# Kernel tuning notes

Measured on AMD Instinct MI355X. Metric: run time of the kernel, lower is better.

Reference implementation:

```python
"""Hybrid parallel-branch backbone (4 layers) for a diffusion / flow-matching generator.

Inputs:
  x      (BATCH, SEQ, D_MODEL)     noisy latent tokens on a (SEQ // GRID_W, GRID_W) grid
  c      (BATCH, D_MODEL)          timestep + pooled-condition vector (adaLN source for latents)
  ctx    (BATCH, CTX_LEN, D_MODEL) context prefix tokens (no grid, no position)
  c_ctx  (D_MODEL,)                learned constant modulation vector for context tokens
  per-layer weights stacked on a leading DEPTH axis
Output:
  (BATCH, SEQ, D_MODEL) latent stream after DEPTH layers and a final RMSNorm.

Each layer: adaLN-modulated RMSNorm -> one combined input projection feeding four parallel
token mixers (A windowed GQA + sink, B 2-D neighbourhood attention, C bidirectional RG-LRU,
D short gated conv) -> per-branch projection to D_MODEL, per-channel sigmoid gates, sum, one
output projection -> gated residual; then adaLN-modulated RMSNorm -> SwiGLU -> gated residual.
Context tokens share all layer weights, are modulated by c_ctx and read only context tokens.
"""
import jax, jax.numpy as jnp
from jax import lax
import numpy as np

D_MODEL = 2048
BATCH = 1
SEQ = 8192
DEPTH = 4

GRID_W = 64
CTX_LEN = 256
EPS = 1e-6
N_MOD = 6
N_BRANCH = 4
BRANCH_W = D_MODEL // 4
A_HEADS = 8
A_KV_HEADS = 2
A_HEAD_DIM = BRANCH_W // A_HEADS
A_WINDOW = 128
A_BLOCK = 128
ROPE_THETA = 10000.0
B_HEADS = 8
B_HEAD_DIM = BRANCH_W // B_HEADS
NB_ROWS = 8
NB_COLS = 16
C_WIDTH = BRANCH_W
C_BLOCKS = 4
C_BLOCK_W = C_WIDTH // C_BLOCKS
C_CONV = 4
C_POW = 8.0
D_WIDTH = BRANCH_W
D_CONV = 3
FFN_HIDDEN = -(-(8 * D_MODEL) // (3 * 256)) * 256
COL_SIZES = (A_HEADS * A_HEAD_DIM, A_KV_HEADS * A_HEAD_DIM, A_KV_HEADS * A_HEAD_DIM,
             BRANCH_W, BRANCH_W, BRANCH_W,
             C_WIDTH, C_WIDTH,
             D_WIDTH, D_WIDTH, D_WIDTH,
             N_BRANCH * D_MODEL)
IN_COLS = sum(COL_SIZES)


F32 = jnp.float32


def _rmsnorm(x, g):
    x32 = x.astype(F32)
    y = x32 * lax.rsqrt(jnp.mean(x32 * x32, axis=-1, keepdims=True) + EPS)
    return y.astype(x.dtype) * g


def _modulate(xn, shift, scale):
    return xn * (1 + scale) + shift


def _split_cols(z):
    return jnp.split(z, np.cumsum(COL_SIZES)[:-1].tolist(), axis=-1)


def _heads(z, n, d):
    return z.reshape(z.shape[0], z.shape[1], n, d)


def _rope_1d(x, pos):
    half = x.shape[-1] // 2
    freqs = ROPE_THETA ** (-jnp.arange(half, dtype=F32) / half)
    ang = pos.astype(F32)[:, None] * freqs[None, :]
    cos = jnp.cos(ang)[None, :, None, :]
    sin = jnp.sin(ang)[None, :, None, :]
    x32 = x.astype(F32)
    x1, x2 = x32[..., :half], x32[..., half:]
    return jnp.concatenate([x1 * cos - x2 * sin, x1 * sin + x2 * cos], axis=-1).astype(x.dtype)


def _rope_2d(x, row, col):
    d = x.shape[-1] // 2
    return jnp.concatenate([_rope_1d(x[..., :d], row), _rope_1d(x[..., d:], col)], axis=-1)


def _dwconv(x, w, left):
    K, T = w.shape[0], x.shape[1]
    xp = jnp.pad(x, ((0, 0), (left, K - 1 - left), (0, 0)))
    out = xp[:, 0:T] * w[0]
    for j in range(1, K):
        out = out + xp[:, j:j + T] * w[j]
    return out


def _window_gqa(q, k, v, qc, kc, vc, sink, with_ctx):
    bsz, seq = q.shape[0], q.shape[1]
    nb = seq // A_BLOCK
    grp = A_HEADS // A_KV_HEADS
    scale = A_HEAD_DIM ** -0.5
    qb = q.reshape(bsz, nb, A_BLOCK, A_KV_HEADS, grp, A_HEAD_DIM)

    def band(t):
        tp = jnp.pad(t, ((0, 0), (A_BLOCK, A_BLOCK), (0, 0), (0, 0)))
        tp = tp.reshape(bsz, nb + 2, A_BLOCK, A_KV_HEADS, A_HEAD_DIM)
        return jnp.concatenate([tp[:, :-2], tp[:, 1:-1], tp[:, 2:]], axis=2)

    kb, vb = band(k), band(v)
    qpos = jnp.arange(seq).reshape(nb, A_BLOCK)
    kpos = (jnp.arange(nb) * A_BLOCK - A_BLOCK)[:, None] + jnp.arange(3 * A_BLOCK)[None, :]
    mask = ((jnp.abs(qpos[:, :, None] - kpos[:, None, :]) <= A_WINDOW)
            & (kpos >= 0)[:, None, :] & (kpos < seq)[:, None, :])
    s_loc = jnp.einsum('bnqhgd,bnkhd->bnhgqk', qb, kb).astype(F32) * scale
    s_loc = jnp.where(mask[None, :, None, None], s_loc, -jnp.inf)
    s_ctx = jnp.einsum('bnqhgd,blhd->bnhgql', qb, kc).astype(F32) * scale
    sink_g = sink.astype(F32).reshape(A_KV_HEADS, grp)
    s_sink = jnp.broadcast_to(sink_g[None, None, :, :, None, None], s_loc.shape[:-1] + (1,))
    p = jax.nn.softmax(jnp.concatenate([s_loc, s_ctx, s_sink], axis=-1), axis=-1).astype(v.dtype)
    nk, nc = 3 * A_BLOCK, kc.shape[1]
    o = (jnp.einsum('bnhgqk,bnkhd->bnqhgd', p[..., :nk], vb)
         + jnp.einsum('bnhgql,blhd->bnqhgd', p[..., nk:nk + nc], vc))
    o = o.reshape(bsz, seq, A_HEADS * A_HEAD_DIM)
    if not with_ctx:
        return o, None
    L = qc.shape[1]
    qcg = qc.reshape(bsz, L, A_KV_HEADS, grp, A_HEAD_DIM)
    sc = jnp.einsum('blhgd,bmhd->bhglm', qcg, kc).astype(F32) * scale
    sc_sink = jnp.broadcast_to(sink_g[None, :, :, None, None], sc.shape[:-1] + (1,))
    pc = jax.nn.softmax(jnp.concatenate([sc, sc_sink], axis=-1), axis=-1).astype(vc.dtype)
    oc = jnp.einsum('bhglm,bmhd->blhgd', pc[..., :L], vc).reshape(bsz, L, A_HEADS * A_HEAD_DIM)
    return o, oc


def _neighbourhood_attn(q, k, v, qc, kc, vc, rel_bias, with_ctx):
    bsz, seq = q.shape[0], q.shape[1]
    rows = seq // GRID_W
    wr = min(NB_ROWS, rows)
    scale = B_HEAD_DIM ** -0.5
    r = jnp.arange(rows)
    row_idx = jnp.clip(r - wr // 2, 0, rows - wr)[:, None] + jnp.arange(wr)[None, :]
    cq = jnp.arange(GRID_W)
    cstart = jnp.clip(cq - NB_COLS // 2, 0, GRID_W - NB_COLS)
    col_ok = (cq[None, :] >= cstart[:, None]) & (cq[None, :] < cstart[:, None] + NB_COLS)
    dr = row_idx - r[:, None] + NB_ROWS - 1
    dc = jnp.clip(cq[None, :] - cq[:, None] + NB_COLS - 1, 0, 2 * NB_COLS - 2)
    bias = rel_bias.astype(F32)[:, dr[:, None, :, None], dc[None, :, None, :]]
    q5 = q.reshape(bsz, rows, GRID_W, B_HEADS, B_HEAD_DIM)

    def gather_rows(t):
        return t.reshape(bsz, rows, GRID_W, B_HEADS, B_HEAD_DIM)[:, row_idx]

    k6, v6 = gather_rows(k), gather_rows(v)
    s_loc = jnp.einsum('brqhd,brikhd->bhrqik', q5, k6).astype(F32) * scale + bias[None]
    s_loc = jnp.where(col_ok[:, None, :], s_loc, -jnp.inf).reshape(bsz, B_HEADS, rows, GRID_W, wr * GRID_W)
    s_ctx = jnp.einsum('brqhd,blhd->bhrql', q5, kc).astype(F32) * scale
    p = jax.nn.softmax(jnp.concatenate([s_loc, s_ctx], axis=-1), axis=-1).astype(v.dtype)
    nk = wr * GRID_W
    p_loc = p[..., :nk].reshape(bsz, B_HEADS, rows, GRID_W, wr, GRID_W)
    o = (jnp.einsum('bhrqik,brikhd->brqhd', p_loc, v6)
         + jnp.einsum('bhrql,blhd->brqhd', p[..., nk:], vc))
    o = o.reshape(bsz, seq, B_HEADS * B_HEAD_DIM)
    if not with_ctx:
        return o, None
    L = qc.shape[1]
    sc = jnp.einsum('blhd,bmhd->bhlm', qc, kc).astype(F32) * scale
    pc = jax.nn.softmax(sc, axis=-1).astype(vc.dtype)
    oc = jnp.einsum('bhlm,bmhd->blhd', pc, vc).reshape(bsz, L, B_HEADS * B_HEAD_DIM)
    return o, oc


def _rglru_gates(u, w_a, b_a, w_x, b_x, lam):
    bsz, T, _ = u.shape
    u32 = u.astype(F32)
    ub = u32.reshape(bsz, T, C_BLOCKS, C_BLOCK_W)
    r = jax.nn.sigmoid(jnp.einsum('btnc,ncd->btnd', ub, w_a.astype(F32)).reshape(bsz, T, C_WIDTH) + b_a.astype(F32))
    i = jax.nn.sigmoid(jnp.einsum('btnc,ncd->btnd', ub, w_x.astype(F32)).reshape(bsz, T, C_WIDTH) + b_x.astype(F32))
    log_a = -C_POW * r * jax.nn.softplus(-lam.astype(F32))
    return jnp.exp(log_a), jnp.sqrt(-jnp.expm1(2.0 * log_a)) * (i * u32)


def _linear_scan(a, b, h0, reverse):
    def combine(e1, e2):
        return e1[0] * e2[0], e2[0] * e1[1] + e2[1]
    acum, bcum = lax.associative_scan(combine, (a, b), axis=1, reverse=reverse)
    return acum * h0[:, None, :] + bcum


def _rglru_bidir(xr, xrc, conv_w, conv_b, w_a, b_a, w_x, b_x, lam, with_ctx):
    u = _dwconv(xr, conv_w, C_CONV // 2) + conv_b
    uc = _dwconv(xrc, conv_w, C_CONV // 2) + conv_b
    lat, ctxs = [], []
    for d in range(2):
        rev = d == 1
        ac, bc = _rglru_gates(uc, w_a[d], b_a[d], w_x[d], b_x[d], lam[d])
        sc = _linear_scan(ac, bc, jnp.zeros_like(bc[:, 0]), rev)
        h0 = sc[:, 0] if rev else sc[:, -1]
        a, b = _rglru_gates(u, w_a[d], b_a[d], w_x[d], b_x[d], lam[d])
        lat.append(_linear_scan(a, b, h0, rev))
        ctxs.append(sc)
    h_lat = (lat[0] + lat[1]).astype(xr.dtype)
    h_ctx = (ctxs[0] + ctxs[1]).astype(xrc.dtype) if with_ctx else None
    return h_lat, h_ctx


def _merge(branches, gate_logits, b_gate, w_branch, w_out):
    g = jax.nn.sigmoid(gate_logits.reshape(gate_logits.shape[:-1] + (N_BRANCH, D_MODEL)) + b_gate)
    merged = g[..., 0, :] * (branches[0] @ w_branch[0])
    for k in range(1, N_BRANCH):
        merged = merged + g[..., k, :] * (branches[k] @ w_branch[k])
    return merged @ w_out


def _token_mixers(h, hc, row, col, w_in, b_gate, a_sink, nb_bias, c_conv_w, c_conv_b,
                  c_w_a, c_b_a, c_w_x, c_b_x, c_lam, d_conv_w, w_branch, w_out, with_ctx):
    qa, ka, va, qb, kb, vb, xr, gr, xd, bd, cd, gt = _split_cols(h @ w_in)
    qac, kac, vac, qbc, kbc, vbc, xrc, grc, xdc, bdc, cdc, gtc = _split_cols(hc @ w_in)
    ya, yac = _window_gqa(_rope_2d(_heads(qa, A_HEADS, A_HEAD_DIM), row, col),
                          _rope_2d(_heads(ka, A_KV_HEADS, A_HEAD_DIM), row, col),
                          _heads(va, A_KV_HEADS, A_HEAD_DIM),
                          _heads(qac, A_HEADS, A_HEAD_DIM), _heads(kac, A_KV_HEADS, A_HEAD_DIM),
                          _heads(vac, A_KV_HEADS, A_HEAD_DIM), a_sink, with_ctx)
    yb, ybc = _neighbourhood_attn(_heads(qb, B_HEADS, B_HEAD_DIM), _heads(kb, B_HEADS, B_HEAD_DIM),
                                  _heads(vb, B_HEADS, B_HEAD_DIM), _heads(qbc, B_HEADS, B_HEAD_DIM),
                                  _heads(kbc, B_HEADS, B_HEAD_DIM), _heads(vbc, B_HEADS, B_HEAD_DIM),
                                  nb_bias, with_ctx)
    hr, hrc = _rglru_bidir(xr, xrc, c_conv_w, c_conv_b, c_w_a, c_b_a, c_w_x, c_b_x, c_lam, with_ctx)
    yr = hr * jax.nn.gelu(gr)
    yd = bd * _dwconv(cd * xd, d_conv_w, D_CONV // 2)
    y = _merge([ya, yb, yr, yd], gt, b_gate, w_branch, w_out)
    if not with_ctx:
        return y, None
    yrc = hrc * jax.nn.gelu(grc)
    ydc = bdc * _dwconv(cdc * xdc, d_conv_w, D_CONV // 2)
    yc = _merge([yac, ybc, yrc, ydc], gtc, b_gate, w_branch, w_out)
    return y, yc


def _swiglu(h, w_ffn_in, w_ffn_out):
    g, u = jnp.split(h @ w_ffn_in, 2, axis=-1)
    return (jax.nn.silu(g) * u) @ w_ffn_out


def setup_inputs(seed: int = 0) -> dict:
    key = jax.random.key(seed)
    ks = jax.random.split(key, 26)
    n = jax.random.normal
    D = D_MODEL
    lam_u = jax.random.uniform(ks[16], (DEPTH, 2, C_WIDTH), F32, 0.9, 0.999)
    lam_s = lam_u ** (1.0 / C_POW)
    return {
        "x": n(ks[0], (BATCH, SEQ, D), F32),
        "c": n(ks[1], (BATCH, D), F32),
        "ctx": n(ks[2], (BATCH, CTX_LEN, D), F32),
        "c_ctx": n(ks[3], (D,), F32),
        "w_mod": n(ks[4], (DEPTH, D, N_MOD * D), F32) * (0.5 * D ** -0.5),
        "b_mod": n(ks[5], (DEPTH, N_MOD * D), F32) * 0.01,
        "norm1": 1.0 + 0.02 * n(ks[6], (DEPTH, D), F32),
        "norm2": 1.0 + 0.02 * n(ks[7], (DEPTH, D), F32),
        "w_in": n(ks[8], (DEPTH, D, IN_COLS), F32) * D ** -0.5,
        "b_gate": n(ks[9], (DEPTH, N_BRANCH, D), F32) * 0.1,
        "a_sink": n(ks[10], (DEPTH, A_HEADS), F32) * 0.5,
        "nb_bias": n(ks[11], (DEPTH, B_HEADS, 2 * NB_ROWS - 1, 2 * NB_COLS - 1), F32) * 0.2,
        "c_conv_w": n(ks[12], (DEPTH, C_CONV, C_WIDTH), F32) * C_CONV ** -0.5,
        "c_conv_b": n(ks[13], (DEPTH, C_WIDTH), F32) * 0.01,
        "c_w_a": n(ks[14], (DEPTH, 2, C_BLOCKS, C_BLOCK_W, C_BLOCK_W), F32) * C_BLOCK_W ** -0.5,
        "c_b_a": n(ks[15], (DEPTH, 2, C_WIDTH), F32) * 0.1,
        "c_w_x": n(ks[17], (DEPTH, 2, C_BLOCKS, C_BLOCK_W, C_BLOCK_W), F32) * C_BLOCK_W ** -0.5,
        "c_b_x": n(ks[18], (DEPTH, 2, C_WIDTH), F32) * 0.1,
        "c_lam": jnp.log(lam_s) - jnp.log1p(-lam_s),
        "d_conv_w": n(ks[19], (DEPTH, D_CONV, D_WIDTH), F32) * D_CONV ** -0.5,
        "w_branch": n(ks[20], (DEPTH, N_BRANCH, BRANCH_W, D), F32) * BRANCH_W ** -0.5,
        "w_out": n(ks[21], (DEPTH, D, D), F32) * D ** -0.5,
        "w_ffn_in": n(ks[22], (DEPTH, D, 2 * FFN_HIDDEN), F32) * D ** -0.5,
        "w_ffn_out": n(ks[23], (DEPTH, FFN_HIDDEN, D), F32) * FFN_HIDDEN ** -0.5,
        "final_norm": 1.0 + 0.02 * n(ks[24], (D,), F32),
    }


def reference(x, c, ctx, c_ctx, w_mod, b_mod, norm1, norm2, w_in, b_gate, a_sink, nb_bias,
              c_conv_w, c_conv_b, c_w_a, c_b_a, c_w_x, c_b_x, c_lam, d_conv_w, w_branch, w_out,
              w_ffn_in, w_ffn_out, final_norm):
    seq = x.shape[1]
    t = jnp.arange(seq)
    row, col = t // GRID_W, t % GRID_W
    xc = ctx
    s_lat = jax.nn.silu(c)
    s_ctx = jax.nn.silu(c_ctx)
    for l in range(DEPTH):
        with_ctx = l < DEPTH - 1
        mod = jnp.split((s_lat @ w_mod[l] + b_mod[l])[:, None, :], N_MOD, axis=-1)
        modc = jnp.split((s_ctx @ w_mod[l] + b_mod[l])[None, None, :], N_MOD, axis=-1)
        h = _modulate(_rmsnorm(x, norm1[l]), mod[0], mod[1])
        hc = _modulate(_rmsnorm(xc, norm1[l]), modc[0], modc[1])
        y, yc = _token_mixers(h, hc, row, col, w_in[l], b_gate[l], a_sink[l], nb_bias[l],
                              c_conv_w[l], c_conv_b[l], c_w_a[l], c_b_a[l], c_w_x[l], c_b_x[l],
                              c_lam[l], d_conv_w[l], w_branch[l], w_out[l], with_ctx)
        x = x + mod[2] * y
        x = x + mod[5] * _swiglu(_modulate(_rmsnorm(x, norm2[l]), mod[3], mod[4]), w_ffn_in[l], w_ffn_out[l])
        if with_ctx:
            xc = xc + modc[2] * yc
            xc = xc + modc[5] * _swiglu(_modulate(_rmsnorm(xc, norm2[l]), modc[3], modc[4]),
                                        w_ffn_in[l], w_ffn_out[l])
    return _rmsnorm(x, final_norm)
```

## Files before the change

kernel.hip:

```cpp
#include <hip/hip_runtime.h>
#include <cstdio>
#include <cstdint>
namespace pg8 {
#define PG8_LAS __attribute__((address_space(3)))
typedef unsigned short bf16_t;
typedef short bf16x8 __attribute__((ext_vector_type(8)));
typedef float f32x4 __attribute__((ext_vector_type(4)));
typedef unsigned u32x4 __attribute__((ext_vector_type(4)));
constexpr int BM = 256, BK = 64, HALF = 128, HTB = HALF * BK * 2  , STAGE_BYTES = 8 * HTB, NXCD = 8, WGM = 8;

__host__ __device__ __forceinline__ int lds_byte(int r, int c) { const int st = (r >> 4) * 2 + (c >> 5), rr = r & 15, cc = c & 31, ob = rr * 64 + cc * 2; return st * 1024 + (ob ^ (((ob >> 9) & 1) << 5)); }
__host__ __device__ __forceinline__ void stage_rc(int b, int& R, int& C) { const int st = b / 1024, sb = b % 1024, swz = sb ^ (((sb >> 9) & 1) << 5); R = (st >> 1) * 16 + swz / 64; C = (st & 1) * 32 + (swz % 64) / 2; }
__host__ __device__ __forceinline__ int perm32(int rho) { const int n = rho >> 4, i = rho & 15; return 8 * (i >> 2) + 4 * n + (i & 3); }

struct Unit { int pm, pn, ko; };
struct Gemm { const bf16_t* A; const bf16_t* Bt; int M, N, K, ld; };

struct StaticOrder {
    int nM, nN, nwg, G, c;
    __host__ __device__ void init(int M, int N, int G_, int c_) { nM = M / BM; nN = N / BM; nwg = nM * nN; G = G_; c = c_; }
    __host__ __device__ bool next(int i, Unit& u) const {
        const long L = (long)i * G + c; if (L >= nwg) return false;
        int wgid = (int)L; { const int q = nwg / NXCD, r = nwg % NXCD, xcd = wgid % NXCD, off = wgid / NXCD; wgid = (xcd < r ? xcd * (q + 1) : r * (q + 1) + (xcd - r) * q) + off; }
        const int nig = WGM * nN, gid = wgid / nig, fm = gid * WGM, gsz = (nM - fm) < WGM ? (nM - fm) : WGM;
        u.pm = fm + ((wgid % nig) % gsz); u.pn = (wgid % nig) / gsz; u.ko = 0; return true;
    }
    __device__ __forceinline__ void a_ready(const Unit&) const {}
    __device__ __forceinline__ void done(const Unit&) const {}
};
typedef float f32x2 __attribute__((ext_vector_type(2)));
typedef __bf16 bf16x2_t __attribute__((ext_vector_type(2)));
__device__ __forceinline__ unsigned cvt_pk_bf16(float lo, float hi) { f32x2 v = {lo, hi}; bf16x2_t b = __builtin_convertvector(v, bf16x2_t); return __builtin_bit_cast(unsigned, b); }
__device__ __forceinline__ float sigmoidf_fast(float x) { return __builtin_amdgcn_rcpf(1.0f + __expf(-x)); }
__device__ __forceinline__ float bf2f(unsigned short b) { return __uint_as_float(((unsigned)b) << 16); }

struct EpiIn {
    static constexpr bool PERM = true, AFTER_DRAIN = false, HAS_MID = false;
    bf16_t* Z; bf16_t* G; const float* bgate; const float* ropec; const float* ropes;
    __device__ __forceinline__ void operator()(const f32x4 (&acc)[2][2][4][2], const Unit& u, int wr, int wc, int fr, int fq) const {
        const int row0 = u.pm * BM + wr * 64 + fr;
        if (u.pn >= 19) {
            const int col0 = (u.pn - 19) * BM + wc * 32 + 8 * fq;
            f32x4 bv[2][2];
#pragma unroll
            for (int bj = 0; bj < 2; ++bj)
#pragma unroll
                for (int n = 0; n < 2; ++n) bv[bj][n] = *(const f32x4*)(bgate + col0 + bj * HALF + 4 * n);
#pragma unroll
            for (int ai = 0; ai < 2; ++ai)
#pragma unroll
                for (int m = 0; m < 4; ++m) { bf16_t* rowp = G + (size_t)(row0 + ai * HALF + m * 16) * 8192 + col0;
#pragma unroll
                    for (int bj = 0; bj < 2; ++bj) { const f32x4 v0 = acc[ai][bj][m][0] + bv[bj][0], v1 = acc[ai][bj][m][1] + bv[bj][1];
                        u32x4 w; w.x = cvt_pk_bf16(sigmoidf_fast(v0[0]), sigmoidf_fast(v0[1])); w.y = cvt_pk_bf16(sigmoidf_fast(v0[2]), sigmoidf_fast(v0[3]));
                        w.z = cvt_pk_bf16(sigmoidf_fast(v1[0]), sigmoidf_fast(v1[1])); w.w = cvt_pk_bf16(sigmoidf_fast(v1[2]), sigmoidf_fast(v1[3]));
                        *(u32x4*)(rowp + bj * HALF) = w; } }
        } else {
            const int colt = u.pn * BM, col0 = colt + wc * 32 + 8 * fq;
            const bool rope_tile = (u.pn <= 2) && (u.pm < 32);
#pragma unroll
            for (int ai = 0; ai < 2; ++ai)
#pragma unroll
                for (int m = 0; m < 4; ++m) { const int t = row0 + ai * HALF + m * 16; bf16_t* rowp = Z + (size_t)t * 4864 + col0;
#pragma unroll
                    for (int bj = 0; bj < 2; ++bj) { f32x4 v0 = acc[ai][bj][m][0], v1 = acc[ai][bj][m][1];
                        if (rope_tile && (colt + bj * HALF < 640)) {
                            const int pos = (wc & 1) ? (t & 63) : (t >> 6);
                            const float* cp = ropec + pos * 16 + 8 * (fq & 1); const float* sp = ropes + pos * 16 + 8 * (fq & 1);
                            const f32x4 c0 = *(const f32x4*)cp, c1 = *(const f32x4*)(cp + 4), s0 = *(const f32x4*)sp, s1 = *(const f32x4*)(sp + 4);
                            f32x4 p0, p1;
#pragma unroll
                            for (int e = 0; e < 4; ++e) { p0[e] = __shfl_xor(v0[e], 32); p1[e] = __shfl_xor(v1[e], 32); }
                            if (fq < 2) { v0 = v0 * c0 - p0 * s0; v1 = v1 * c1 - p1 * s1; }
                            else        { v0 = p0 * s0 + v0 * c0; v1 = p1 * s1 + v1 * c1; }
                        }
                        u32x4 w; w.x = cvt_pk_bf16(v0[0], v0[1]); w.y = cvt_pk_bf16(v0[2], v0[3]); w.z = cvt_pk_bf16(v1[0], v1[1]); w.w = cvt_pk_bf16(v1[2], v1[3]);
                        *(u32x4*)(rowp + bj * HALF) = w; } }
        }
    }
};

struct EpiMerge {
    static constexpr bool PERM = true, AFTER_DRAIN = false, HAS_MID = true;
    const bf16_t* G; bf16_t* O;
    __device__ __forceinline__ void mid(f32x4 (&acc)[2][2][4][2], const Unit& u, int seg, int wr, int wc, int fr, int fq) const {
        int row0 = u.pm * BM + wr * 64 + fr; asm volatile("" : "+v"(row0));
        const int col0 = u.pn * BM + wc * 32 + 8 * fq;
#pragma unroll
        for (int ai = 0; ai < 2; ++ai)
#pragma unroll
            for (int m = 0; m < 4; ++m) { const bf16_t* rowp = G + (size_t)(row0 + ai * HALF + m * 16) * 8192 + col0 + seg * 2048;
#pragma unroll
                for (int bj = 0; bj < 2; ++bj) { const u32x4 ga = *(const u32x4*)(rowp + bj * HALF), gb = *(const u32x4*)(rowp + 2048 + bj * HALF);
#pragma unroll
                    for (int e = 0; e < 4; ++e) { const unsigned a = ga[e], b = gb[e];
                        const float a0 = fmaxf(__uint_as_float(a << 16), 1e-30f), a1 = fmaxf(__uint_as_float(a & 0xffff0000u), 1e-30f);
                        const float b0 = fmaxf(__uint_as_float(b << 16), 1e-30f), b1 = fmaxf(__uint_as_float(b & 0xffff0000u), 1e-30f);
                        acc[ai][bj][m][e >> 1][(e & 1) * 2]     *= a0 * __builtin_amdgcn_rcpf(b0);
                        acc[ai][bj][m][e >> 1][(e & 1) * 2 + 1] *= a1 * __builtin_amdgcn_rcpf(b1); } }
                asm volatile("" ::: "memory"); }
    }
    __device__ __forceinline__ void operator()(const f32x4 (&acc)[2][2][4][2], const Unit& u, int wr, int wc, int fr, int fq) const {
        const int row0 = u.pm * BM + wr * 64 + fr, col0 = u.pn * BM + wc * 32 + 8 * fq;
#pragma unroll
        for (int ai = 0; ai < 2; ++ai)
#pragma unroll
            for (int m = 0; m < 4; ++m) { const size_t r = (size_t)(row0 + ai * HALF + m * 16); const bf16_t* gp = G + r * 8192 + col0 + 3 * 2048; bf16_t* op = O + r * 2048 + col0;
#pragma unroll
                for (int bj = 0; bj < 2; ++bj) { const u32x4 g = *(const u32x4*)(gp + bj * HALF); float gv[8];
#pragma unroll
                    for (int e = 0; e < 4; ++e) { gv[2 * e] = fmaxf(__uint_as_float(g[e] << 16), 1e-30f); gv[2 * e + 1] = fmaxf(__uint_as_float(g[e] & 0xffff0000u), 1e-30f); }
                    const f32x4 v0 = acc[ai][bj][m][0], v1 = acc[ai][bj][m][1];
                    u32x4 w; w.x = cvt_pk_bf16(v0[0] * gv[0], v0[1] * gv[1]); w.y = cvt_pk_bf16(v0[2] * gv[2], v0[3] * gv[3]); w.z = cvt_pk_bf16(v1[0] * gv[4], v1[1] * gv[5]); w.w = cvt_pk_bf16(v1[2] * gv[6], v1[3] * gv[7]);
                    *(u32x4*)(op + bj * HALF) = w; }
                asm volatile("" ::: "memory"); }
    }
};

struct EpiResid {
    static constexpr bool PERM = false, AFTER_DRAIN = false, HAS_MID = false;
    float* xl; float* xc; const float* gate_l; const float* gate_c;
    __device__ __forceinline__ void operator()(const f32x4 (&acc)[2][2][4][2], const Unit& u, int wr, int wc, int fr, int fq) const {
        const int row0 = u.pm * BM + wr * 64 + fr, col0 = u.pn * BM + wc * 32 + 4 * fq;
        const bool lat = u.pm < 32;
        float* X = lat ? xl : (xc - (size_t)8192 * 2048); const float* gate = lat ? gate_l : gate_c;
        f32x4 gv[2][2];
#pragma unroll
        for (int bj = 0; bj < 2; ++bj)
#pragma unroll
            for (int n = 0; n < 2; ++n) gv[bj][n] = *(const f32x4*)(gate + col0 + bj * HALF + n * 16);
#pragma unroll
        for (int ai = 0; ai < 2; ++ai)
#pragma unroll
            for (int m = 0; m < 4; ++m) { float* rowp = X + (size_t)(row0 + ai * HALF + m * 16) * 2048 + col0;
#pragma unroll
                for (int bj = 0; bj < 2; ++bj)
#pragma unroll
                    for (int n = 0; n < 2; ++n) { f32x4* q = (f32x4*)(rowp + bj * HALF + n * 16); *q = *q + gv[bj][n] * acc[ai][bj][m][n]; }
                if (m & 1) asm volatile("" ::: "memory"); }
    }
};

struct EpiSwiglu {
    static constexpr bool PERM = true, AFTER_DRAIN = false, HAS_MID = false;
    bf16_t* O;
    __device__ __forceinline__ void operator()(const f32x4 (&acc)[2][2][4][2], const Unit& u, int wr, int wc, int fr, int fq) const {
        const int row0 = u.pm * BM + wr * 64 + fr, col0 = u.pn * HALF + wc * 32 + 8 * fq;
#pragma unroll
        for (int ai = 0; ai < 2; ++ai)
#pragma unroll
            for (int m = 0; m < 4; ++m) { bf16_t* op = O + (size_t)(row0 + ai * HALF + m * 16) * 5632 + col0; float o[8];
#pragma unroll
                for (int n = 0; n < 2; ++n)
#pragma unroll
                    for (int e = 0; e < 4; ++e) { const float g = acc[ai][0][m][n][e], uu = acc[ai][1][m][n][e]; o[4 * n + e] = g * sigmoidf_fast(g) * uu; }
                u32x4 w; w.x = cvt_pk_bf16(o[0], o[1]); w.y = cvt_pk_bf16(o[2], o[3]); w.z = cvt_pk_bf16(o[4], o[5]); w.w = cvt_pk_bf16(o[6], o[7]);
                *(u32x4*)op = w; }
    }
};


struct SplitKOrder {
    int pm, nN, S, ksub, G, c;
    __host__ __device__ bool next(int i, Unit& u) const { const int L = i * G + (G - 1 - c); if (L >= nN * S) return false; u.pm = pm; u.pn = L % nN; u.ko = (L / nN) * ksub; return true; }
    __device__ __forceinline__ void a_ready(const Unit&) const {}
    __device__ __forceinline__ void done(const Unit&) const {}
};
struct EpiSlab {
    static constexpr bool PERM = false, AFTER_DRAIN = false, HAS_MID = false;
    float* slab; int ksub;
    __device__ __forceinline__ void operator()(const f32x4 (&acc)[2][2][4][2], const Unit& u, int wr, int wc, int fr, int fq) const {
        const int row0 = wr * 64 + fr, col0 = u.pn * BM + wc * 32 + 4 * fq;
        float* base = slab + (size_t)(u.ko / ksub) * 256 * 2048;
#pragma unroll
        for (int ai = 0; ai < 2; ++ai)
#pragma unroll
            for (int m = 0; m < 4; ++m) { float* rowp = base + (size_t)(row0 + ai * HALF + m * 16) * 2048 + col0;
#pragma unroll
                for (int bj = 0; bj < 2; ++bj)
#pragma unroll
                    for (int n = 0; n < 2; ++n) *(f32x4*)(rowp + bj * HALF + n * 16) = acc[ai][bj][m][n]; }
    }
};
template <class Epi, class Sched, bool ALIGN_EPI = false, bool SP2 = false>
__device__ __forceinline__ void gemm_phase(PG8_LAS unsigned char* lds, const Gemm g, const Sched& S, const Epi& E) {
    int tid_ = threadIdx.x; asm volatile("" : "+v"(tid_));
    const int tid = tid_, wid = __builtin_amdgcn_readfirstlane(tid >> 6), lane = tid & 63, wr = wid >> 2, wc = wid & 3, fr = lane & 15, fq = lane >> 4;
    const int K = g.ld, nt = g.K / BK;
    unsigned voffA[2], voffB[2];
#pragma unroll
    for (int i = 0; i < 2; ++i) { int R, C; stage_rc(tid * 16 + i * 8192, R, C); const int Rb = Epi::PERM ? ((R & ~31) + perm32(R & 31)) : R;
        voffA[i] = (unsigned)(R * K + C) * 2u; voffB[i] = (unsigned)(Rb * K + C) * 2u; }
    const size_t kstep = (size_t)(BK * 2);
    const size_t hstep = (size_t)HALF * K * 2;
    const size_t tstep = 2 * hstep;
    const unsigned ldsw = (unsigned)wid * 1024u;
    const int aoff = lds_byte(wr * 64 + fr, fq * 8), boff = lds_byte(wc * 32 + fr, fq * 8);
#define PG8_SA(b, h) (((b) * 2 + (h)) * HTB)
#define PG8_SB(b, h) ((4 + (b) * 2 + (h)) * HTB)
#define PG8_STAGE(bufoff, gbase, voff) do { _Pragma("unroll") for (int _i = 0; _i < 2; ++_i) \
        __builtin_amdgcn_global_load_lds((const unsigned*)((const char*)(gbase) + (voff)[_i]), (PG8_LAS unsigned*)(lds + (bufoff) + ldsw + _i * 8192), 16, 0, 0); } while (0)
#define PG8_LDA(dst, b, h) do { _Pragma("unroll") for (int m = 0; m < 4; ++m) _Pragma("unroll") for (int k = 0; k < 2; ++k) dst[m][k] = *(const PG8_LAS bf16x8*)(lds + PG8_SA(b, h) + aoff + m * 2048 + k * 1024); } while (0)
#define PG8_LDB(dst, b, h) do { _Pragma("unroll") for (int n = 0; n < 2; ++n) _Pragma("unroll") for (int k = 0; k < 2; ++k) dst[n][k] = *(const PG8_LAS bf16x8*)(lds + PG8_SB(b, h) + boff + n * 2048 + k * 1024); } while (0)
#define PG8_MMA(ai, bj, At, Bt) do { __builtin_amdgcn_s_setprio(1); _Pragma("unroll") for (int m = 0; m < 4; ++m) _Pragma("unroll") for (int n = 0; n < 2; ++n) _Pragma("unroll") for (int k = 0; k < 2; ++k) \
        acc[ai][bj][m][n] = __builtin_amdgcn_mfma_f32_16x16x32_bf16(Bt[n][k], At[m][k], acc[ai][bj][m][n], 0, 0, 0); __builtin_amdgcn_s_setprio(0); } while (0)
#define PG8_WAIT_V(n) asm volatile("s_waitcnt vmcnt(" #n ")" ::: "memory")
#define PG8_WAIT_L(n) asm volatile("s_waitcnt lgkmcnt(" #n ")" ::: "memory")
#define PG8_BAR __builtin_amdgcn_s_barrier()
#define PG8_SCHED __builtin_amdgcn_sched_barrier(0)
    Unit cur, nxt; int ui = 0;
    if (!S.next(0, cur)) return;
    f32x4 acc[2][2][4][2];
#pragma unroll
    for (int a = 0; a < 2; ++a)
#pragma unroll
        for (int b = 0; b < 2; ++b)
#pragma unroll
            for (int m = 0; m < 4; ++m)
#pragma unroll
                for (int n = 0; n < 2; ++n) acc[a][b][m][n] = (f32x4){0.f, 0.f, 0.f, 0.f};
    bf16x8 At[4][2], B0[2][2], B1[2][2];
    const char* cA = (const char*)g.A + (size_t)cur.pm * tstep + (size_t)cur.ko * 2; const char* cB = (const char*)g.Bt + (size_t)cur.pn * tstep + (size_t)cur.ko * 2;
    S.a_ready(cur);
    if constexpr (SP2) {
        PG8_STAGE(PG8_SB(0, 0), cB, voffB); PG8_STAGE(PG8_SB(0, 1), cB + hstep, voffB); PG8_STAGE(PG8_SA(0, 0), cA, voffA); PG8_STAGE(PG8_SA(0, 1), cA + hstep, voffA);
        if (wr == 1) PG8_BAR;
        PG8_WAIT_V(2); PG8_BAR;
        PG8_STAGE(PG8_SB(1, 0), cB + kstep, voffB); PG8_STAGE(PG8_SA(1, 0), cA + kstep, voffA); PG8_STAGE(PG8_SB(1, 1), cB + hstep + kstep, voffB);
        PG8_WAIT_V(6); PG8_BAR;
    } else {
        PG8_STAGE(PG8_SB(0, 0), cB, voffB); PG8_STAGE(PG8_SA(0, 0), cA, voffA); PG8_STAGE(PG8_SB(0, 1), cB + hstep, voffB); PG8_STAGE(PG8_SA(0, 1), cA + hstep, voffA);
        if (wr == 1) PG8_BAR;
        PG8_WAIT_V(4); PG8_BAR;
        PG8_STAGE(PG8_SB(1, 0), cB + kstep, voffB); PG8_STAGE(PG8_SA(1, 0), cA + kstep, voffA); PG8_STAGE(PG8_SB(1, 1), cB + hstep + kstep, voffB);
        PG8_WAIT_V(6); PG8_BAR;
    }
    for (;;) {
        const bool has_next = S.next(ui + 1, nxt);
        const char* nA = has_next ? (const char*)g.A + (size_t)nxt.pm * tstep + (size_t)nxt.ko * 2 : cA; const char* nB = has_next ? (const char*)g.Bt + (size_t)nxt.pn * tstep + (size_t)nxt.ko * 2 : cB;
        for (int t = 0; t < nt; t += 2) {
            const bool last = (t == nt - 2);
            const char* a1 = cA + (size_t)(t + 1) * kstep;
            const char* a2 = last ? nA : cA + (size_t)(t + 2) * kstep; const char* b2 = last ? nB : cB + (size_t)(t + 2) * kstep;
            const char* a3 = a2 + kstep; const char* b3 = b2 + kstep;
            if (last && has_next) S.a_ready(nxt);
            if constexpr (SP2) {
            PG8_LDB(B0, 0, 0); PG8_LDB(B1, 0, 1); PG8_SCHED; PG8_LDA(At, 0, 0); PG8_STAGE(PG8_SA(1, 1), a1 + hstep, voffA);
            PG8_WAIT_V(8); PG8_WAIT_L(0); PG8_BAR; PG8_MMA(0, 0, At, B0); PG8_MMA(0, 1, At, B1); PG8_BAR; PG8_SCHED;
            PG8_LDA(At, 0, 1); PG8_STAGE(PG8_SB(0, 0), b2, voffB); PG8_STAGE(PG8_SB(0, 1), b2 + hstep, voffB); PG8_STAGE(PG8_SA(0, 0), a2, voffA);
            PG8_WAIT_V(8); PG8_WAIT_L(0); PG8_BAR; PG8_MMA(1, 0, At, B0); PG8_MMA(1, 1, At, B1); PG8_BAR; PG8_SCHED;
            PG8_LDB(B0, 1, 0); PG8_LDB(B1, 1, 1); PG8_SCHED; PG8_LDA(At, 1, 0); PG8_STAGE(PG8_SA(0, 1), a2 + hstep, voffA);
            PG8_WAIT_V(8); PG8_WAIT_L(0); PG8_BAR; PG8_MMA(0, 0, At, B0); PG8_MMA(0, 1, At, B1); PG8_BAR; PG8_SCHED;
            PG8_LDA(At, 1, 1); PG8_STAGE(PG8_SB(1, 0), b3, voffB); PG8_STAGE(PG8_SB(1, 1), b3 + hstep, voffB); PG8_STAGE(PG8_SA(1, 0), a3, voffA);
            PG8_WAIT_V(8); PG8_WAIT_L(0); PG8_BAR; PG8_MMA(1, 0, At, B0); PG8_MMA(1, 1, At, B1); PG8_BAR; PG8_SCHED;
            } else {
            PG8_LDB(B0, 0, 0); PG8_SCHED; PG8_LDA(At, 0, 0); PG8_STAGE(PG8_SA(1, 1), a1 + hstep, voffA);
            PG8_WAIT_L(8); PG8_BAR; PG8_WAIT_L(0); PG8_MMA(0, 0, At, B0); PG8_BAR; PG8_SCHED;
            PG8_LDB(B1, 0, 1); PG8_STAGE(PG8_SB(0, 0), b2, voffB);
            PG8_BAR; PG8_WAIT_L(0); PG8_MMA(0, 1, At, B1); PG8_BAR;
            PG8_LDA(At, 0, 1); PG8_STAGE(PG8_SA(0, 0), a2, voffA);
            PG8_BAR; PG8_WAIT_L(0); PG8_MMA(1, 0, At, B0); PG8_BAR; PG8_SCHED;
            PG8_STAGE(PG8_SB(0, 1), b2 + hstep, voffB);
            PG8_WAIT_V(6); PG8_BAR; PG8_MMA(1, 1, At, B1); PG8_BAR;
            PG8_LDB(B0, 1, 0); PG8_SCHED; PG8_LDA(At, 1, 0); PG8_STAGE(PG8_SA(0, 1), a2 + hstep, voffA);
            PG8_WAIT_L(8); PG8_BAR; PG8_WAIT_L(0); PG8_MMA(0, 0, At, B0); PG8_BAR; PG8_SCHED;
            PG8_LDB(B1, 1, 1); PG8_STAGE(PG8_SB(1, 0), b3, voffB);
            PG8_BAR; PG8_WAIT_L(0); PG8_MMA(0, 1, At, B1); PG8_BAR;
            PG8_LDA(At, 1, 1); PG8_STAGE(PG8_SA(1, 0), a3, voffA);
            PG8_BAR; PG8_WAIT_L(0); PG8_MMA(1, 0, At, B0); PG8_BAR; PG8_SCHED;
            PG8_STAGE(PG8_SB(1, 1), b3 + hstep, voffB);
            PG8_WAIT_V(6); PG8_BAR; PG8_MMA(1, 1, At, B1); PG8_BAR;
            }
            if constexpr (Epi::HAS_MID) { if ((((t + 2) & 7) == 0) && ((t + 2) < nt)) E.mid(acc, cur, ((t + 2) >> 3) - 1, wr, wc, fr, fq); }
        }
        if constexpr (ALIGN_EPI) { if (wr == 0) PG8_BAR; }
        if constexpr (!Epi::AFTER_DRAIN) { E(acc, cur, wr, wc, fr, fq); S.done(cur); }
        if (!has_next) break;
#pragma unroll
        for (int a = 0; a < 2; ++a)
#pragma unroll
            for (int b = 0; b < 2; ++b)
#pragma unroll
                for (int m = 0; m < 4; ++m)
#pragma unroll
                    for (int n = 0; n < 2; ++n) acc[a][b][m][n] = (f32x4){0.f, 0.f, 0.f, 0.f};
        cur = nxt; cA = nA; cB = nB; ++ui;
        if constexpr (ALIGN_EPI) { if (wr == 1) PG8_BAR; }
    }
    PG8_WAIT_V(0);
    if constexpr (!ALIGN_EPI) { if (wr == 0) PG8_BAR; }
    PG8_BAR;
    if constexpr (Epi::AFTER_DRAIN) { E.fused(acc, cur, wr, wc, fr, fq, lds, wid, lane); S.done(cur); }
#undef PG8_SA
#undef PG8_SB
#undef PG8_STAGE
#undef PG8_LDA
#undef PG8_LDB
#undef PG8_MMA
#undef PG8_WAIT_V
#undef PG8_WAIT_L
#undef PG8_BAR
#undef PG8_SCHED
}
}

constexpr int NWAVES = 8;
constexpr int DM = 2048, SEQ = 8192, CTXL = 256, MT = SEQ + CTXL, DEPTH = 4, GRIDW = 64;
constexpr int INC = 13056, ZC = 4864, GC = 8192, BW = 512, FHID = 5632, F2 = 2 * FHID, NMOD = 6 * DM;
constexpr int ZC_QA = 0, ZC_KA = 512, ZC_VA = 640, ZC_QB = 768, ZC_KB = 1280, ZC_VB = 1792, ZC_XR = 2304, ZC_GR = 2816, ZC_XD = 3328, ZC_BD = 3840, ZC_CD = 4352;
constexpr float EPS = 1e-6f, LOG2E = 1.4426950408889634f;
constexpr int NPL = 9;
constexpr int N_PHASES = 2 + DEPTH * NPL;
#ifndef MK_ONE_LAUNCH
#define MK_ONE_LAUNCH 1
#endif
constexpr size_t MiB = 1u << 20;
constexpr size_t WS_CTL = 0, CTL_ZERO_BYTES = 1 * MiB;
constexpr size_t WS_MOD = 1 * MiB;
constexpr size_t WS_ROPE = 2 * MiB;
constexpr size_t WS_GW = 3 * MiB;
constexpr size_t WS_XC = 5 * MiB;
constexpr size_t WS_PS = 7 * MiB;
constexpr size_t WS_AB = 16 * MiB;
constexpr size_t WS_H = 88 * MiB;
constexpr size_t WS_Z = 124 * MiB;
constexpr size_t WS_G = 204 * MiB;
constexpr size_t WS_BR = 336 * MiB;
constexpr size_t WS_MG = 372 * MiB;
constexpr size_t WS_FH = 408 * MiB;
constexpr size_t WS_W = 512 * MiB;
constexpr size_t WL_IN = 0, WL_BR = 51 * MiB, WL_OUT = 59 * MiB, WL_F1 = 67 * MiB, WL_F2 = 111 * MiB, WL_STRIDE = 133 * MiB;
constexpr size_t WS_END = WS_W + DEPTH * WL_STRIDE;
constexpr size_t WS_SLAB = WS_END + 80 * MiB;
constexpr size_t WS_NEED = WS_SLAB + 24 * MiB;
static_assert((size_t)INC * DM * 2 <= WL_BR && (size_t)DM * DM * 2 <= WL_OUT - WL_BR && (size_t)F2 * DM * 2 <= WL_F2 - WL_F1 && (size_t)DM * FHID * 2 <= WL_STRIDE - WL_F2, "weight map");
static_assert(WS_AB + (size_t)4 * MT * 512 * 4 <= WS_H && WS_H + (size_t)MT * DM * 2 <= WS_Z && WS_Z + (size_t)MT * ZC * 2 <= WS_G && WS_G + (size_t)MT * GC * 2 <= WS_BR && WS_FH + (size_t)MT * FHID * 2 <= WS_W, "d_ws map");
constexpr int CW_BAR = 4096;
constexpr int RING_BYTES = 131072;
constexpr int LDSCTL_OFF = RING_BYTES, MISC_OFF = LDSCTL_OFF + 320;
constexpr int LDS_BYTES = 147456;

#define GAS __attribute__((address_space(1)))
#define LAS __attribute__((address_space(3)))
typedef unsigned short bf16;
typedef unsigned v4u __attribute__((ext_vector_type(4)));
typedef unsigned v2u __attribute__((ext_vector_type(2)));
typedef float f32x4 __attribute__((ext_vector_type(4)));
typedef float f32x16 __attribute__((ext_vector_type(16)));
typedef short bf16x8 __attribute__((ext_vector_type(8)));
typedef short s16x4 __attribute__((ext_vector_type(4)));
typedef GAS unsigned gu32;
#define RLX_AGENT __ATOMIC_RELAXED, __HIP_MEMORY_SCOPE_AGENT
#define LDS_WAIT() asm volatile("s_waitcnt lgkmcnt(0)" ::: "memory")
__device__ __forceinline__ unsigned f2bf(float f) { unsigned u = __builtin_bit_cast(unsigned, f); return (u + 0x7fffu + ((u >> 16) & 1u)) >> 16; }
__device__ __forceinline__ unsigned pk2(float lo, float hi) { return f2bf(lo) | (f2bf(hi) << 16); }
__device__ __forceinline__ float bflo(unsigned w) { return __uint_as_float(w << 16); }
__device__ __forceinline__ float bfhi(unsigned w) { return __uint_as_float(w & 0xffff0000u); }
__device__ __forceinline__ float bf1(bf16 b) { return __uint_as_float(((unsigned)b) << 16); }
__device__ __forceinline__ float sigm(float x) { return __builtin_amdgcn_rcpf(1.0f + __expf(-x)); }

#define XB_TMO      128
#define XB_XCNT(j)  (256  + 64 * (j))
#define XB_XSUB(j)  (1280 + 64 * (j))
#define XB_XGEN(j)  (2304 + 64 * (j))
#define XB_TOP      3328
#define XB_TOPGEN   3392
#define XCD_BAR_WORDS 3456
#define XB_SPIN_CAP (1u << 18)

__device__ __forceinline__ unsigned xb_ld(unsigned* p)              { return __hip_atomic_load(p, __ATOMIC_RELAXED, __HIP_MEMORY_SCOPE_AGENT); }
__device__ __forceinline__ unsigned xb_add(unsigned* p, unsigned v) { return __hip_atomic_fetch_add(p, v, __ATOMIC_RELAXED, __HIP_MEMORY_SCOPE_AGENT); }
__device__ __forceinline__ unsigned xb_xcc_id() { return (unsigned)__builtin_amdgcn_s_getreg((3 << 11) | 20) & 0xFu; }
#define XB_SPIN(cond, bar) do { unsigned _sp = 0; while (cond) { __builtin_amdgcn_s_sleep(1); \
    if ((++_sp & 255u) == 0u) { if (xb_ld(&(bar)[XB_TMO])) break; if (_sp > XB_SPIN_CAP) { atomicAdd(&(bar)[XB_TMO], 1u); break; } } } } while (0)

struct XcdBarrier {
    unsigned* bar; unsigned x;
    volatile LAS unsigned* st;
};

__device__ __forceinline__ XcdBarrier xcd_barrier_post(unsigned* bar, volatile LAS unsigned* st) {
    XcdBarrier b; b.bar = bar; b.x = xb_xcc_id(); b.st = st;
    if (threadIdx.x == 0) (void)xb_add(&bar[XB_XCNT(b.x)], 1u);
    return b;
}
__device__ __forceinline__ void xcd_barrier_complete(unsigned* bar, unsigned x, unsigned& nloc, unsigned& nx) {
    const unsigned G = gridDim.x * gridDim.y * gridDim.z;
    unsigned sum, cnt, mine, sp = 0u;
    for (;;) {
        sum = 0u; cnt = 0u; mine = 0u;
#pragma unroll
        for (unsigned j = 0; j < 16; ++j) { const unsigned c = xb_ld(&bar[XB_XCNT(j)]); sum += c; cnt += (c > 0u) ? 1u : 0u; mine = (j == x) ? c : mine; }
        if (sum == G) break;
        __builtin_amdgcn_s_sleep(1);
        if ((++sp & 255u) == 0u) { if (xb_ld(&bar[XB_TMO])) break; if (sp > XB_SPIN_CAP) { atomicAdd(&bar[XB_TMO], 1u); break; } }
    }
    nloc = mine > 0u ? mine : 1u; nx = cnt > 0u ? cnt : 1u;
}

__device__ __forceinline__ void xcd_barrier(const XcdBarrier& b) {
    asm volatile("s_waitcnt vmcnt(0)" ::: "memory");
    __syncthreads();
    if (threadIdx.x == 0) {
        unsigned* bar = b.bar;
        __builtin_amdgcn_s_waitcnt(0);
        unsigned nloc = b.st[0], nx = b.st[1];
        if (nloc == 0u) { xcd_barrier_complete(bar, b.x, nloc, nx); b.st[0] = nloc; b.st[1] = nx; }
        const unsigned old = xb_add(&bar[XB_XSUB(b.x)], 1u);
        const unsigned gen = old / nloc;
        if (old + 1u == (gen + 1u) * nloc) {
            __builtin_amdgcn_fence(__ATOMIC_RELEASE, "agent");
            asm volatile("s_waitcnt vmcnt(0)" ::: "memory");
            const unsigned og = xb_add(&bar[XB_TOP], 1u);
            const unsigned tg = og / nx;
            if (og + 1u == (tg + 1u) * nx) xb_add(&bar[XB_TOPGEN], 1u);
            else XB_SPIN(xb_ld(&bar[XB_TOPGEN]) == tg, bar);
            __builtin_amdgcn_fence(__ATOMIC_ACQUIRE, "agent");
            xb_add(&bar[XB_XGEN(b.x)], 1u);
            asm volatile("s_waitcnt vmcnt(0)" ::: "memory");
        } else {
            XB_SPIN(xb_ld(&bar[XB_XGEN(b.x)]) == gen, bar);
            __builtin_amdgcn_fence(__ATOMIC_ACQUIRE, "agent");
            asm volatile("s_waitcnt vmcnt(0)" ::: "memory");
        }
    }
    __syncthreads();
}

#define KAS __attribute__((address_space(4)))
struct Args { const float* in[25]; float* out; unsigned char* ws; int ph_lo, ph_hi; };
struct Frame {
    LAS unsigned char* lds;
    volatile LAS unsigned* MISC;
    gu32* ctl;
    int tid, lane, wave, G;
    const KAS Args* ka;
    float* out; unsigned char* ws;
};
enum { I_X = 0, I_C, I_CTX, I_CCTX, I_WMOD, I_BMOD, I_NORM1, I_NORM2, I_WIN, I_BGATE, I_ASINK, I_NBBIAS, I_CCONVW, I_CCONVB, I_CWA, I_CBA, I_CWX, I_CBX, I_CLAM, I_DCONVW, I_WBR, I_WOUT, I_WF1, I_WF2, I_FNORM };

__device__ __forceinline__ float wave_sum(float v) {
#pragma unroll
    for (int o = 1; o < 64; o <<= 1) v += __shfl_xor(v, o);
    return v;
}

__device__ __forceinline__ void transpose_item(const float* W, int ldw, int k0, int n0, bf16* dst, int ldt, LAS float* scr, int lane) {
#pragma unroll 8
    for (int i = 0; i < 32; ++i) { const int kk = 2 * i + (lane >> 5); scr[kk * 33 + (lane & 31)] = W[(size_t)(k0 + kk) * ldw + n0 + (lane & 31)]; }
    LDS_WAIT(); asm volatile("" ::: "memory");
    const int c = lane & 7;
#pragma unroll
    for (int j = 0; j < 4; ++j) { const int n = (lane >> 3) + 8 * j; const LAS float* s = scr + (8 * c) * 33 + n;
        v4u o; o.x = pk2(s[0 * 33], s[1 * 33]); o.y = pk2(s[2 * 33], s[3 * 33]); o.z = pk2(s[4 * 33], s[5 * 33]); o.w = pk2(s[6 * 33], s[7 * 33]);
        *(GAS v4u*)(dst + (size_t)n * ldt + 8 * c) = o; }
    LDS_WAIT(); asm volatile("" ::: "memory");
}

__device__ __forceinline__ void p0_prologue(Frame& F) {
    const int gw = blockIdx.x * NWAVES + F.wave, NGW = F.G * NWAVES;
    const int gt = blockIdx.x * (NWAVES * 64) + F.tid, NGT = F.G * NWAVES * 64;
    if (gt < 2048) {
        const int pos = gt >> 4, i = gt & 15;
        const float freq = exp2f(-(float)i * (13.287712379549449f / 16.0f));
        const float ang = (float)pos * freq;
        const float k = rintf(ang * 0.15915494309189535f);
        float r = fmaf(-k, 6.28125f, ang); r = fmaf(-k, 0.0019353071795864769f, r);
        float* rc = (float*)(F.ws + WS_ROPE);
        rc[gt] = __cosf(r); rc[2048 + gt] = __sinf(r);
    }
    {
        const f32x4* xs = (const f32x4*)F.ka->in[I_X]; f32x4* xd = (f32x4*)F.out;
        for (int i = gt; i < SEQ * DM / 4; i += NGT) xd[i] = xs[i];
        const f32x4* cs = (const f32x4*)F.ka->in[I_CTX]; f32x4* cd = (f32x4*)(F.ws + WS_XC);
        for (int i = gt; i < CTXL * DM / 4; i += NGT) cd[i] = cs[i];
    }
    {
        LAS float* sl = (LAS float*)F.lds;
        LAS float* sc = sl + 2048;
        LAS float* red = sc + 2048;
        for (int i = F.tid; i < 2048; i += NWAVES * 64) { const float a = F.ka->in[I_C][i], b = F.ka->in[I_CCTX][i]; sl[i] = a * sigm(a); sc[i] = b * sigm(b); }
        __syncthreads();
        const int half = F.lane >> 5, c4 = F.lane & 31;
        for (int item = blockIdx.x; item < DEPTH * 96; item += F.G) {
            const int l = item / 96, col0 = (item % 96) * 128;
            const float* W = F.ka->in[I_WMOD] + (size_t)l * DM * NMOD + col0 + 4 * c4;
            f32x4 al = {0.f, 0.f, 0.f, 0.f}, ac = {0.f, 0.f, 0.f, 0.f};
#pragma unroll 8
            for (int i = 0; i < 128; ++i) { const int row = F.wave * 256 + 2 * i + half; const f32x4 v = *(const f32x4*)(W + (size_t)row * NMOD); al += sl[row] * v; ac += sc[row] * v; }
#pragma unroll
            for (int e = 0; e < 4; ++e) { al[e] += __shfl_xor(al[e], 32); ac[e] += __shfl_xor(ac[e], 32); }
            if (half == 0) { *(LAS f32x4*)(red + (F.wave * 2 + 0) * 128 + 4 * c4) = al; *(LAS f32x4*)(red + (F.wave * 2 + 1) * 128 + 4 * c4) = ac; }
            __syncthreads();
            if (F.tid < 256) { const int which = F.tid >> 7, col = F.tid & 127; float s = F.ka->in[I_BMOD][l * NMOD + col0 + col];
#pragma unroll
                for (int w = 0; w < 8; ++w) s += red[(w * 2 + which) * 128 + col];
                ((float*)(F.ws + WS_MOD))[(size_t)(l * 2 + which) * NMOD + col0 + col] = s; }
            __syncthreads();
        }
    }
    {
        LAS float* scr = (LAS float*)(F.lds + F.wave * 16384);
        constexpr int I_IN = (DM / 64) * (INC / 32), I_BR = 4 * (BW / 64) * (DM / 32), I_OUT = (DM / 64) * (DM / 32), I_F1 = (DM / 64) * (F2 / 32), I_F2 = (FHID / 64) * (DM / 32);
        constexpr int PER_L = I_IN + I_BR + I_OUT + I_F1 + I_F2, I_GW = 64 * 8;
        constexpr int NITEMS = DEPTH * PER_L + I_GW;
        for (int it = gw; it < NITEMS; it += NGW) {
            if (it >= DEPTH * PER_L) {
                const int r = it - DEPTH * PER_L, mi = r >> 3, sub = r & 7, kb = sub >> 2, nb = sub & 3;
                const int blk = mi & 3, map = (mi >> 2) & 1, ld = mi >> 3;
                const float* W = (map ? F.ka->in[I_CWX] : F.ka->in[I_CWA]) + (size_t)(ld * 4 + blk) * 16384;
                bf16* dst = (bf16*)(F.ws + WS_GW) + (size_t)mi * 16384 + (size_t)(32 * nb) * 128 + 64 * kb;
                transpose_item(W, 128, 64 * kb, 32 * nb, dst, 128, scr, F.lane);
                continue;
            }
            const int l = it / PER_L; int r = it % PER_L;
            unsigned char* wl = F.ws + WS_W + (size_t)l * WL_STRIDE;
            if (r < I_IN) { const int nblk = INC / 32, kb = r / nblk, nb = r % nblk;
                transpose_item(F.ka->in[I_WIN] + (size_t)l * DM * INC, INC, 64 * kb, 32 * nb, (bf16*)(wl + WL_IN) + (size_t)(32 * nb) * DM + 64 * kb, DM, scr, F.lane); continue; }
            r -= I_IN;
            if (r < I_BR) { const int per = (BW / 64) * (DM / 32), k = r / per, rr = r % per, nblk = DM / 32, kb = rr / nblk, nb = rr % nblk;
                transpose_item(F.ka->in[I_WBR] + (size_t)(l * 4 + k) * BW * DM, DM, 64 * kb, 32 * nb, (bf16*)(wl + WL_BR) + (size_t)(32 * nb) * DM + k * BW + 64 * kb, DM, scr, F.lane); continue; }
            r -= I_BR;
            if (r < I_OUT) { const int nblk = DM / 32, kb = r / nblk, nb = r % nblk;
                transpose_item(F.ka->in[I_WOUT] + (size_t)l * DM * DM, DM, 64 * kb, 32 * nb, (bf16*)(wl + WL_OUT) + (size_t)(32 * nb) * DM + 64 * kb, DM, scr, F.lane); continue; }
            r -= I_OUT;
            if (r < I_F1) { const int nblk = F2 / 32, kb = r / nblk, nb = r % nblk; const int n0 = 32 * nb;
                const int j = n0 < FHID ? n0 : n0 - FHID; const int drow = (j >> 7) * 256 + (n0 < FHID ? 0 : 128) + (j & 127);
                transpose_item(F.ka->in[I_WF1] + (size_t)l * DM * F2, F2, 64 * kb, n0, (bf16*)(wl + WL_F1) + (size_t)drow * DM + 64 * kb, DM, scr, F.lane); continue; }
            r -= I_F1;
            { const int nblk = DM / 32, kb = r / nblk, nb = r % nblk;
                transpose_item(F.ka->in[I_WF2] + (size_t)l * FHID * DM, DM, 64 * kb, 32 * nb, (bf16*)(wl + WL_F2) + (size_t)(32 * nb) * FHID + 64 * kb, FHID, scr, F.lane); }
        }
    }
}

template <int NS> __device__ __forceinline__ void norm_phase(Frame& F, int l, int which, int nrows, bool pend, const float* pgate) {
    const int gw = blockIdx.x * NWAVES + F.wave, NGW = F.G * NWAVES;
    const float* gain = (which ? F.ka->in[I_NORM2] : F.ka->in[I_NORM1]) + l * DM;
    bf16* H = (bf16*)(F.ws + WS_H);
    for (int m = gw; m < nrows; m += NGW) {
        const bool lat = m < SEQ;
        const float* xrow = lat ? F.out + (size_t)m * DM : (const float*)(F.ws + WS_XC) + (size_t)(m - SEQ) * DM;
        const float* mod = (const float*)(F.ws + WS_MOD) + (size_t)(l * 2 + (lat ? 0 : 1)) * NMOD + (which ? 3 * DM : 0);
        f32x4 v[8]; float ss = 0.f;
#pragma unroll
        for (int j = 0; j < 8; ++j) v[j] = *(const f32x4*)(xrow + 4 * F.lane + 256 * j);
        if (!lat && pend) {
            const float* sp = (const float*)(F.ws + WS_SLAB) + (size_t)(m - SEQ) * DM + 4 * F.lane;
#pragma unroll
            for (int j = 0; j < 8; ++j) { f32x4 t[NS];
#pragma unroll
                for (int s = 0; s < NS; ++s) t[s] = *(const f32x4*)(sp + (size_t)s * CTXL * DM + 256 * j);
                f32x4 a = t[0];
#pragma unroll
                for (int s = 1; s < NS; ++s) a += t[s];
                v[j] += *(const f32x4*)(pgate + 4 * F.lane + 256 * j) * a;
                *(f32x4*)((float*)(F.ws + WS_XC) + (size_t)(m - SEQ) * DM + 4 * F.lane + 256 * j) = v[j]; }
        }
#pragma unroll
        for (int j = 0; j < 8; ++j) ss += (v[j][0] * v[j][0] + v[j][1] * v[j][1]) + (v[j][2] * v[j][2] + v[j][3] * v[j][3]);
        const float rstd = 1.0f / sqrtf(wave_sum(ss) * (1.0f / DM) + EPS);
#pragma unroll
        for (int j = 0; j < 8; ++j) { const int c = 4 * F.lane + 256 * j;
            const f32x4 g = *(const f32x4*)(gain + c), sh = *(const f32x4*)(mod + c), scl = *(const f32x4*)(mod + DM + c);
            const f32x4 o = (v[j] * rstd * g) * (1.0f + scl) + sh;
            v2u w; w.x = pk2(o[0], o[1]); w.y = pk2(o[2], o[3]);
            *(v2u*)(H + (size_t)m * DM + c) = w; }
    }
}
__device__ __forceinline__ void final_norm_phase(Frame& F) {
    const int gw = blockIdx.x * NWAVES + F.wave, NGW = F.G * NWAVES;
    const float* gain = F.ka->in[I_FNORM];
    for (int m = gw; m < SEQ; m += NGW) {
        float* xrow = F.out + (size_t)m * DM;
        f32x4 v[8]; float ss = 0.f;
#pragma unroll
        for (int j = 0; j < 8; ++j) { v[j] = *(const f32x4*)(xrow + 4 * F.lane + 256 * j); ss += (v[j][0] * v[j][0] + v[j][1] * v[j][1]) + (v[j][2] * v[j][2] + v[j][3] * v[j][3]); }
        const float rstd = 1.0f / sqrtf(wave_sum(ss) * (1.0f / DM) + EPS);
#pragma unroll
        for (int j = 0; j < 8; ++j) { const int c = 4 * F.lane + 256 * j; const f32x4 g = *(const f32x4*)(gain + c); *(f32x4*)(xrow + c) = (v[j] * rstd) * g; }
    }
}

#define MFMA32(a, b, c) __builtin_amdgcn_mfma_f32_32x32x16_bf16((a), (b), (c), 0, 0, 0)
__device__ __forceinline__ int crow(int reg, int h) { return (reg & 3) + 8 * (reg >> 2) + 4 * h; }
typedef short v4i16_t __attribute__((ext_vector_type(4)));
__device__ __forceinline__ s16x4 tr_read(LAS unsigned char* p) { return __builtin_bit_cast(s16x4, __builtin_amdgcn_ds_read_tr16_b64_v4i16((LAS v4i16_t*)p)); }
__device__ __forceinline__ unsigned cvtpk(float lo, float hi) { return pg8::cvt_pk_bf16(lo, hi); }

constexpr int VPITCH = 144;
constexpr int ATT_WAVE_LDS = 32 * VPITCH + 1920;
constexpr float ATT_SCALE = 0.125f;
constexpr float NEG_BIG = -1.0e30f;

struct AttnState { f32x16 o0, o1; float m, l; };
template <class ScoreFn>
__device__ __forceinline__ void attn_keytile(AttnState& st, const bf16x8 (&qf)[4], const bf16* Kp, const bf16* Vp, LAS unsigned char* vlds, int lane, const ScoreFn& sf) {
    const int r = lane & 31, h = lane >> 5;
    bf16x8 kf[4];
#pragma unroll
    for (int ds = 0; ds < 4; ++ds) kf[ds] = *(const bf16x8*)(Kp + (size_t)r * ZC + 16 * ds + 8 * h);
    {
        const bf16* vsrc = Vp + (size_t)(lane >> 1) * ZC + (lane & 1) * 32;
        const v4u a0 = *(const v4u*)(vsrc), a1 = *(const v4u*)(vsrc + 8), a2 = *(const v4u*)(vsrc + 16), a3 = *(const v4u*)(vsrc + 24);
        LAS v4u* dst = (LAS v4u*)(vlds + (lane >> 1) * VPITCH + (lane & 1) * 64);
        dst[0] = a0; dst[1] = a1; dst[2] = a2; dst[3] = a3;
    }
    f32x16 s;
#pragma unroll
    for (int i = 0; i < 16; ++i) s[i] = 0.f;
#pragma unroll
    for (int ds = 0; ds < 4; ++ds) s = MFMA32(kf[ds], qf[ds], s);
    float mt = NEG_BIG;
#pragma unroll
    for (int i = 0; i < 16; ++i) { s[i] = sf(s[i], crow(i, h), r); mt = fmaxf(mt, s[i]); }
    mt = fmaxf(mt, __shfl_xor(mt, 32));
    const float mn = fmaxf(st.m, mt), alpha = __builtin_amdgcn_exp2f(st.m - mn);
    float ps = 0.f;
#pragma unroll
    for (int i = 0; i < 16; ++i) { s[i] = __builtin_amdgcn_exp2f(s[i] - mn); ps += s[i]; }
    st.l = st.l * alpha + ps; st.m = mn;
#pragma unroll
    for (int i = 0; i < 16; ++i) { st.o0[i] *= alpha; st.o1[i] *= alpha; }
    v4u p0, p1;
    p0.x = cvtpk(s[0], s[1]); p0.y = cvtpk(s[2], s[3]); p0.z = cvtpk(s[4], s[5]); p0.w = cvtpk(s[6], s[7]);
    p1.x = cvtpk(s[8], s[9]); p1.y = cvtpk(s[10], s[11]); p1.z = cvtpk(s[12], s[13]); p1.w = cvtpk(s[14], s[15]);
    const bf16x8 pf0 = __builtin_bit_cast(bf16x8, p0), pf1 = __builtin_bit_cast(bf16x8, p1);
    asm volatile("" ::: "memory");
    const int i16 = lane & 15, q = i16 >> 2, p = i16 & 3, dhalf = (lane >> 4) & 1;
    LAS unsigned char* vb = vlds + (4 * h + q) * VPITCH + (16 * dhalf + 4 * p) * 2;
#pragma unroll
    for (int dt = 0; dt < 2; ++dt) {
        const s16x4 lo0 = tr_read(vb + dt * 64), hi0 = tr_read(vb + 8 * VPITCH + dt * 64);
        const s16x4 lo1 = tr_read(vb + 16 * VPITCH + dt * 64), hi1 = tr_read(vb + 24 * VPITCH + dt * 64);
        const bf16x8 v0 = (bf16x8){lo0[0], lo0[1], lo0[2], lo0[3], hi0[0], hi0[1], hi0[2], hi0[3]};
        const bf16x8 v1 = (bf16x8){lo1[0], lo1[1], lo1[2], lo1[3], hi1[0], hi1[1], hi1[2], hi1[3]};
        if (dt == 0) { st.o0 = MFMA32(v0, pf0, st.o0); st.o0 = MFMA32(v1, pf1, st.o0); }
        else         { st.o1 = MFMA32(v0, pf0, st.o1); st.o1 = MFMA32(v1, pf1, st.o1); }
    }
    asm volatile("" ::: "memory");
}
__device__ __forceinline__ void attn_store(const AttnState& st, float linv, bf16* Op  , int lane) {
    const int r = lane & 31, h = lane >> 5;
    bf16* rowp = Op + (size_t)r * DM + 4 * h;
#pragma unroll
    for (int g = 0; g < 4; ++g) {
        v2u w0, w1;
        w0.x = cvtpk(st.o0[4 * g] * linv, st.o0[4 * g + 1] * linv); w0.y = cvtpk(st.o0[4 * g + 2] * linv, st.o0[4 * g + 3] * linv);
        w1.x = cvtpk(st.o1[4 * g] * linv, st.o1[4 * g + 1] * linv); w1.y = cvtpk(st.o1[4 * g + 2] * linv, st.o1[4 * g + 3] * linv);
        *(v2u*)(rowp + 8 * g) = w0; *(v2u*)(rowp + 32 + 8 * g) = w1;
    }
}
__device__ __forceinline__ void attn_init(AttnState& st) {
#pragma unroll
    for (int i = 0; i < 16; ++i) { st.o0[i] = 0.f; st.o1[i] = 0.f; }
    st.m = NEG_BIG; st.l = 0.f;
}
__device__ __forceinline__ void load_q(bf16x8 (&qf)[4], const bf16* Qp, int lane) {
    const int r = lane & 31, h = lane >> 5;
#pragma unroll
    for (int ds = 0; ds < 4; ++ds) qf[ds] = *(const bf16x8*)(Qp + (size_t)r * ZC + 16 * ds + 8 * h);
}

struct ScorePlain { __device__ __forceinline__ float operator()(float s, int, int) const { return s * (ATT_SCALE * LOG2E); } };
struct ScoreWin {
    int dk;
    __device__ __forceinline__ float operator()(float s, int krow, int qr) const { const int d = dk + krow - qr; return (d >= -128 && d <= 128) ? s * (ATT_SCALE * LOG2E) : NEG_BIG; }
};
struct ScoreNb {
    const LAS float* tab;
    int kc0, cq0, dr;
    __device__ __forceinline__ float operator()(float s, int krow, int qr) const {
        const int ck = kc0 + krow, cq = cq0 + qr; int cs = cq - 8; cs = cs < 0 ? 0 : (cs > 48 ? 48 : cs);
        int dc = ck - cq + 15; dc = dc < 0 ? 0 : (dc > 30 ? 30 : dc);
        const float b = tab[dr * 31 + dc];
        return (ck >= cs && ck < cs + 16) ? (s * ATT_SCALE + b) * LOG2E : NEG_BIG;
    }
};

__device__ __forceinline__ void attn_item(Frame& F, int l, int idx, int nqt, LAS unsigned char* wlds) {
    const int lane = F.lane;
    const bf16* Z = (const bf16*)(F.ws + WS_Z); bf16* BR = (bf16*)(F.ws + WS_BR);
    const bool isB = idx >= nqt * 8; if (isB) idx -= nqt * 8;
    const int qt = idx >> 3, hq = idx & 7;
    const bool lat = qt < 256; const int qrow0 = lat ? 32 * qt : SEQ + 32 * (qt - 256);
    AttnState st; attn_init(st); bf16x8 qf[4];
    if (!isB) {
        const int hk = hq >> 2;
        load_q(qf, Z + (size_t)qrow0 * ZC + ZC_QA + hq * 64, lane);
        const bf16* Kc = Z + ZC_KA + hk * 64; const bf16* Vc = Z + ZC_VA + hk * 64;
        if (lat) {
            const int p0 = qrow0; int klo = p0 - 128; if (klo < 0) klo = 0; int khi = p0 + 160; if (khi > SEQ) khi = SEQ;
            for (int k0 = klo; k0 < khi; k0 += 32) { ScoreWin sf{k0 - p0}; attn_keytile(st, qf, Kc + (size_t)k0 * ZC, Vc + (size_t)k0 * ZC, wlds, lane, sf); }
        }
        for (int j = 0; j < 8; ++j) { ScorePlain sf; const size_t kr = (size_t)(SEQ + 32 * j) * ZC; attn_keytile(st, qf, Kc + kr, Vc + kr, wlds, lane, sf); }
        float lsum = st.l + __shfl_xor(st.l, 32);
        lsum += __builtin_amdgcn_exp2f(F.ka->in[I_ASINK][l * 8 + hq] * LOG2E - st.m);
        attn_store(st, 1.0f / lsum, BR + (size_t)qrow0 * DM + hq * 64, lane);
    } else {
        load_q(qf, Z + (size_t)qrow0 * ZC + ZC_QB + hq * 64, lane);
        const bf16* Kc = Z + ZC_KB + hq * 64; const bf16* Vc = Z + ZC_VB + hq * 64;
        if (lat) {
            LAS float* tab = (LAS float*)(wlds + 32 * VPITCH);
            const float* bsrc = F.ka->in[I_NBBIAS] + (size_t)(l * 8 + hq) * 465;
            for (int i = lane; i < 465; i += 64) tab[i] = bsrc[i];
            asm volatile("s_waitcnt lgkmcnt(0)" ::: "memory");
            const int gr = qt >> 1, cq0 = (qt & 1) * 32; int kr0 = gr - 4; kr0 = kr0 < 0 ? 0 : (kr0 > 120 ? 120 : kr0);
            for (int i = 0; i < 8; ++i) { const int kr = kr0 + i;
#pragma unroll 1
                for (int c = 0; c < 2; ++c) { const int kc0 = c ? (cq0 ^ 32) : cq0; ScoreNb sf{tab, kc0, cq0, kr - gr + 7};
                    const size_t ko = (size_t)(kr * GRIDW + kc0) * ZC; attn_keytile(st, qf, Kc + ko, Vc + ko, wlds, lane, sf); } }
        }
        for (int j = 0; j < 8; ++j) { ScorePlain sf; const size_t kr = (size_t)(SEQ + 32 * j) * ZC; attn_keytile(st, qf, Kc + kr, Vc + kr, wlds, lane, sf); }
        const float lsum = st.l + __shfl_xor(st.l, 32);
        attn_store(st, 1.0f / lsum, BR + (size_t)qrow0 * DM + 512 + hq * 64, lane);
    }
}

__device__ __forceinline__ void dconv_phase(Frame& F, int l, int nrows) {
    const int gt = blockIdx.x * (NWAVES * 64) + F.tid, NGT = F.G * NWAVES * 64;
    const bf16* Z = (const bf16*)(F.ws + WS_Z); bf16* BR = (bf16*)(F.ws + WS_BR);
    const float* w = F.ka->in[I_DCONVW] + (size_t)l * 3 * 512;
    for (int it = gt; it < nrows * 64; it += NGT) {
        const int row = it >> 6, c0 = (it & 63) * 8;
        const int lo = row < SEQ ? 0 : SEQ, hi = row < SEQ ? SEQ : MT;
        float acc[8];
#pragma unroll
        for (int e = 0; e < 8; ++e) acc[e] = 0.f;
#pragma unroll
        for (int j = 0; j < 3; ++j) { const int rr = row + j - 1;
            if (rr >= lo && rr < hi) { const v4u cd = *(const v4u*)(Z + (size_t)rr * ZC + ZC_CD + c0), xd = *(const v4u*)(Z + (size_t)rr * ZC + ZC_XD + c0);
                const f32x4 w0 = *(const f32x4*)(w + j * 512 + c0), w1 = *(const f32x4*)(w + j * 512 + c0 + 4);
#pragma unroll
                for (int e = 0; e < 4; ++e) { acc[2 * e] += (e < 2 ? w0[2 * e] : w1[2 * e - 4]) * (bflo(cd[e]) * bflo(xd[e])); acc[2 * e + 1] += (e < 2 ? w0[2 * e + 1] : w1[2 * e - 3]) * (bfhi(cd[e]) * bfhi(xd[e])); } } }
        const v4u bd = *(const v4u*)(Z + (size_t)row * ZC + ZC_BD + c0);
        v4u o;
#pragma unroll
        for (int e = 0; e < 4; ++e) o[e] = pk2(acc[2 * e] * bflo(bd[e]), acc[2 * e + 1] * bfhi(bd[e]));
        *(v4u*)(BR + (size_t)row * DM + 1536 + c0) = o;
    }
}

__device__ __forceinline__ float gelu_tanh(float x) { const float z = 0.7978845608028654f * (x + 0.044715f * x * x * x); const float e = __expf(2.0f * z); return 0.5f * x * (1.0f + (1.0f - 2.0f * __builtin_amdgcn_rcpf(e + 1.0f))); }
constexpr int UB_PITCH = 1040;
__device__ __forceinline__ void scan_gate_item(Frame& F, int l, int c) {
    const bf16* Z = (const bf16*)(F.ws + WS_Z);
    float* AB = (float*)(F.ws + WS_AB);
    float* PS = (float*)(F.ws + WS_PS);
    LAS float* U32 = (LAS float*)F.lds;
    LAS unsigned char* Ub = F.lds + 65536;
    const int row_c = 64 * c;
    const int lo = row_c < SEQ ? 0 : SEQ, hi = row_c < SEQ ? SEQ : MT;
    const int lane = F.lane, r = lane & 31, h = lane >> 5;
    for (int sub = 0; sub < 2; ++sub) {
        const int row0 = row_c + 32 * sub;
        {
            const int ch = F.tid;
            const float* cw = F.ka->in[I_CCONVW] + (size_t)l * 4 * 512; const float w0 = cw[ch], w1 = cw[512 + ch], w2 = cw[1024 + ch], w3 = cw[1536 + ch], cb = F.ka->in[I_CCONVB][l * 512 + ch];
            const bf16* xp = Z + ZC_XR + ch;
            float xm2 = (row0 - 2 >= lo) ? bf1(xp[(size_t)(row0 - 2) * ZC]) : 0.f, xm1 = (row0 - 1 >= lo) ? bf1(xp[(size_t)(row0 - 1) * ZC]) : 0.f, x0 = bf1(xp[(size_t)row0 * ZC]);
#pragma unroll 4
            for (int tt = 0; tt < 32; ++tt) { const int rp = row0 + tt + 1; const float xp1 = (rp < hi) ? bf1(xp[(size_t)rp * ZC]) : 0.f;
                const float u = cb + w0 * xm2 + w1 * xm1 + w2 * x0 + w3 * xp1;
                U32[tt * 512 + ch] = u; *(LAS bf16*)(Ub + tt * UB_PITCH + ch * 2) = (bf16)f2bf(u);
                xm2 = xm1; xm1 = x0; x0 = xp1; }
        }
        __syncthreads();
        {
            const int dir = F.wave >> 2, n = F.wave & 3;
            bf16x8 af[8];
#pragma unroll
            for (int kk = 0; kk < 8; ++kk) af[kk] = *(const LAS bf16x8*)(Ub + r * UB_PITCH + (n * 128 + 16 * kk + 8 * h) * 2);
            const bf16* GWa = (const bf16*)(F.ws + WS_GW) + (size_t)((((l * 2 + dir) * 2 + 0) * 4 + n)) * 16384;
            const bf16* GWx = GWa + (size_t)4 * 16384;
            float* Ao = AB + ((size_t)(dir * 2 + 0) * MT + row0) * 512; float* Bo = AB + ((size_t)(dir * 2 + 1) * MT + row0) * 512;
#pragma unroll 1
            for (int g = 0; g < 4; ++g) {
                f32x16 pa, px;
#pragma unroll
                for (int i = 0; i < 16; ++i) { pa[i] = 0.f; px[i] = 0.f; }
                const bf16* wa = GWa + (size_t)(32 * g + r) * 128 + 8 * h; const bf16* wx = GWx + (size_t)(32 * g + r) * 128 + 8 * h;
#pragma unroll
                for (int kk = 0; kk < 8; ++kk) { pa = MFMA32(af[kk], *(const bf16x8*)(wa + 16 * kk), pa); px = MFMA32(af[kk], *(const bf16x8*)(wx + 16 * kk), px); }
                const int ch = n * 128 + 32 * g + r, pidx = (l * 2 + dir) * 512 + ch;
                const float ba = F.ka->in[I_CBA][pidx], bx = F.ka->in[I_CBX][pidx], lam = F.ka->in[I_CLAM][pidx];
                const float sp = log1pf(__expf(-lam));
#pragma unroll
                for (int i = 0; i < 16; ++i) { const int tt = crow(i, h);
                    const float rr = sigm(pa[i] + ba), ii = sigm(px[i] + bx), la = -8.0f * rr * sp;
                    const float a = __expf(la), b = sqrtf(-expm1f(2.0f * la)) * (ii * U32[tt * 512 + ch]);
                    Ao[(size_t)tt * 512 + ch] = a; Bo[(size_t)tt * 512 + ch] = b; }
            }
        }
        asm volatile("s_waitcnt vmcnt(0)" ::: "memory");
        __syncthreads();
    }
    {
        const int ch = F.tid;
        const float* Af = AB + ((size_t)0 * MT + row_c) * 512 + ch; const float* Bf = AB + ((size_t)1 * MT + row_c) * 512 + ch;
        const float* Abk = AB + ((size_t)2 * MT + row_c) * 512 + ch; const float* Bbk = AB + ((size_t)3 * MT + row_c) * 512 + ch;
        float P = 1.f, S = 0.f;
#pragma unroll 8
        for (int t = 0; t < 64; ++t) { const float a = Af[(size_t)t * 512], b = Bf[(size_t)t * 512]; S = a * S + b; P *= a; }
        PS[((size_t)(0 * 132 + c) * 512 + ch) * 2] = P; PS[((size_t)(0 * 132 + c) * 512 + ch) * 2 + 1] = S;
        P = 1.f; S = 0.f;
#pragma unroll 8
        for (int t = 63; t >= 0; --t) { const float a = Abk[(size_t)t * 512], b = Bbk[(size_t)t * 512]; S = a * S + b; P *= a; }
        PS[((size_t)(1 * 132 + c) * 512 + ch) * 2] = P; PS[((size_t)(1 * 132 + c) * 512 + ch) * 2 + 1] = S;
    }
    __syncthreads();
}
__device__ __forceinline__ void scan_final_item(Frame& F, int c) {
    const bf16* Z = (const bf16*)(F.ws + WS_Z); bf16* BR = (bf16*)(F.ws + WS_BR);
    const float* AB = (const float*)(F.ws + WS_AB); const float* PS = (const float*)(F.ws + WS_PS);
    LAS float* HF = (LAS float*)F.lds;
    const int ch = F.tid, row_c = 64 * c;
    float hf = 0.f, hb = 0.f;
    { const int nbefore = c >= 128 ? c - 128 : c + 4;
      for (int k = 0; k < nbefore; ++k) { const int cc = k < 4 ? 128 + k : k - 4; const float2 ps = *(const float2*)(PS + ((size_t)(0 * 132 + cc) * 512 + ch) * 2); hf = ps.x * hf + ps.y; } }
    { const int nbefore = c >= 128 ? 131 - c : 4 + (127 - c);
      for (int k = 0; k < nbefore; ++k) { const int cc = k < 4 ? 131 - k : 127 - (k - 4); const float2 ps = *(const float2*)(PS + ((size_t)(1 * 132 + cc) * 512 + ch) * 2); hb = ps.x * hb + ps.y; } }
    const float* Af = AB + ((size_t)0 * MT + row_c) * 512 + ch; const float* Bf = AB + ((size_t)1 * MT + row_c) * 512 + ch;
    const float* Abk = AB + ((size_t)2 * MT + row_c) * 512 + ch; const float* Bbk = AB + ((size_t)3 * MT + row_c) * 512 + ch;
#pragma unroll 8
    for (int t = 0; t < 64; ++t) { hf = Af[(size_t)t * 512] * hf + Bf[(size_t)t * 512]; HF[t * 512 + ch] = hf; }
#pragma unroll 8
    for (int t = 63; t >= 0; --t) { hb = Abk[(size_t)t * 512] * hb + Bbk[(size_t)t * 512];
        const float gr = bf1(Z[(size_t)(row_c + t) * ZC + ZC_GR + ch]);
        BR[(size_t)(row_c + t) * DM + 1024 + ch] = (bf16)f2bf((HF[t * 512 + ch] + hb) * gelu_tanh(gr)); }
}

__global__ void __launch_bounds__(NWAVES * 64, 2) mk_fwd(Args args) {
    extern __shared__ __attribute__((aligned(16))) unsigned char lds[];
    Frame F;
    F.lds = (LAS unsigned char*)lds;
    F.MISC = (volatile LAS unsigned*)(F.lds + MISC_OFF);
    F.tid = threadIdx.x; F.lane = F.tid & 63; F.wave = __builtin_amdgcn_readfirstlane(F.tid >> 6);
    F.G = gridDim.x;
    F.ka = (const KAS Args*)__builtin_amdgcn_kernarg_segment_ptr();
    F.out = args.out; F.ws = args.ws;
    F.ctl = (gu32*)(F.ws + WS_CTL);
    for (int u = F.tid; u < (LDS_BYTES - LDSCTL_OFF) / 4; u += NWAVES * 64) ((LAS unsigned*)(F.lds + LDSCTL_OFF))[u] = 0u;
    __syncthreads();
#if MK_ONE_LAUNCH
    XcdBarrier bar = xcd_barrier_post((unsigned*)(F.ctl + CW_BAR), F.MISC + 8);
#define GRID_BAR() xcd_barrier(bar)
#else
#define GRID_BAR() do { } while (0)
#endif
    const int lo = args.ph_lo, hi = args.ph_hi;
#define IN(k) (lo <= (k) && (k) < hi)
#ifndef PHMASK
#define PHMASK 0x7ff
#endif
#define PHON(b) (((PHMASK) >> (b)) & 1)
#ifndef REPMASK
#define REPMASK 0
#endif
#define REPS(b) ((((REPMASK) >> (b)) & 1) ? 2 : 1)
#define FRESH() do { int t_ = threadIdx.x; asm volatile("" : "+v"(t_)); F.tid = t_; F.lane = t_ & 63; } while (0)
#define SEAM(k) do { if (IN(k) && IN((k) + 1)) GRID_BAR(); } while (0)

    for (int rep_ = 0; rep_ < REPS(0); ++rep_) { if (rep_) GRID_BAR(); if (PHON(0) && IN(0)) { FRESH(); p0_prologue(F); } }
    SEAM(0);

    for (int l = 0; l < DEPTH; ++l) {
        const int pb = 1 + l * NPL;
        const bool last = (l == DEPTH - 1);
        const int Mg = last ? SEQ : MT;
        unsigned char* wl = F.ws + WS_W + (size_t)l * WL_STRIDE;
        const float* modl = (const float*)(F.ws + WS_MOD) + (size_t)(l * 2) * NMOD; const float* modc = modl + NMOD;

        for (int rep_ = 0; rep_ < REPS(1); ++rep_) { if (rep_) GRID_BAR();
        if (PHON(1) && IN(pb + 0)) { FRESH(); norm_phase<11>(F, l, 0, MT, rep_ == 0 && l > 0, modc - 2 * NMOD + 5 * DM); }
        }
        SEAM(pb + 0);

        for (int rep_ = 0; rep_ < REPS(2); ++rep_) { if (rep_) GRID_BAR();
        if (PHON(2) && IN(pb + 1)) {
            pg8::Gemm g{(const pg8::bf16_t*)(F.ws + WS_H), (const pg8::bf16_t*)(wl + WL_IN), MT, INC, DM, DM}; pg8::StaticOrder S; S.init(MT, INC, F.G, (int)blockIdx.x);
            pg8::EpiIn E{(pg8::bf16_t*)(F.ws + WS_Z), (pg8::bf16_t*)(F.ws + WS_G), F.ka->in[I_BGATE] + (size_t)l * GC, (const float*)(F.ws + WS_ROPE), (const float*)(F.ws + WS_ROPE) + 2048};
            pg8::gemm_phase<pg8::EpiIn, pg8::StaticOrder, true, true>(F.lds, g, S, E);
        }
        }
        SEAM(pb + 1);

        for (int rep_ = 0; rep_ < REPS(3); ++rep_) { if (rep_) GRID_BAR();
        if (PHON(3) && IN(pb + 2)) {
            FRESH(); __syncthreads();
#ifndef MIXMASK
#define MIXMASK 15
#endif
            if (MIXMASK & 1) for (int c = blockIdx.x; c < 132; c += F.G) scan_gate_item(F, l, c);
            FRESH();
            __syncthreads();
            const int nqt = last ? 256 : 264, nitems = 2 * nqt * 8;
            const int gw = blockIdx.x * NWAVES + F.wave, NGW = F.G * NWAVES;
            LAS unsigned char* wlds = F.lds + F.wave * ATT_WAVE_LDS;
            for (int it = gw; it < nitems; it += NGW) { const bool isb = it >= nqt * 8; if ((MIXMASK & 2) && !isb) attn_item(F, l, it, nqt, wlds); if ((MIXMASK & 4) && isb) attn_item(F, l, it, nqt, wlds); }
            FRESH(); if (MIXMASK & 8) dconv_phase(F, l, last ? SEQ : MT);
        }
        }
        SEAM(pb + 2);

        for (int rep_ = 0; rep_ < REPS(4); ++rep_) { if (rep_) GRID_BAR();
        if (PHON(4) && IN(pb + 3)) {
            FRESH(); __syncthreads();
            const int nch = last ? 128 : 132;
            for (int c = blockIdx.x; c < nch; c += F.G) { scan_final_item(F, c); __syncthreads(); }
        }
        }
        SEAM(pb + 3);

        for (int rep_ = 0; rep_ < REPS(5); ++rep_) { if (rep_) GRID_BAR();
        if (PHON(5) && IN(pb + 4)) {
            __syncthreads();
            pg8::Gemm g{(const pg8::bf16_t*)(F.ws + WS_BR), (const pg8::bf16_t*)(wl + WL_BR), Mg, DM, DM, DM}; pg8::StaticOrder S; S.init(Mg, DM, F.G, (int)blockIdx.x);
            pg8::EpiMerge E{(const pg8::bf16_t*)(F.ws + WS_G), (pg8::bf16_t*)(F.ws + WS_MG)};
            pg8::gemm_phase<pg8::EpiMerge, pg8::StaticOrder, true, true>(F.lds, g, S, E);
        }
        }
        SEAM(pb + 4);

        for (int rep_ = 0; rep_ < REPS(6); ++rep_) { if (rep_) GRID_BAR();
        if (PHON(6) && IN(pb + 5)) {
            pg8::Gemm g{(const pg8::bf16_t*)(F.ws + WS_MG), (const pg8::bf16_t*)(wl + WL_OUT), SEQ, DM, DM, DM}; pg8::StaticOrder S; S.init(SEQ, DM, F.G, (int)blockIdx.x);
            pg8::EpiResid E{rep_ ? (float*)(F.ws + WS_END) : F.out, rep_ ? (float*)(F.ws + WS_END) + (size_t)SEQ * DM : (float*)(F.ws + WS_XC), modl + 2 * DM, modc + 2 * DM};
            pg8::gemm_phase<pg8::EpiResid, pg8::StaticOrder, true, true>(F.lds, g, S, E);
            if (!last) {
                pg8::Gemm gc{(const pg8::bf16_t*)(F.ws + WS_MG), (const pg8::bf16_t*)(wl + WL_OUT), MT, DM, 256, DM}; pg8::SplitKOrder SC{32, DM / 256, 8, 256, F.G, (int)blockIdx.x};
                pg8::EpiSlab EC{(float*)(F.ws + WS_SLAB), 256};
                pg8::gemm_phase<pg8::EpiSlab, pg8::SplitKOrder, true, true>(F.lds, gc, SC, EC);
            }
        }
        }
        SEAM(pb + 5);

        for (int rep_ = 0; rep_ < REPS(7); ++rep_) { if (rep_) GRID_BAR();
        if (PHON(7) && IN(pb + 6)) { FRESH(); norm_phase<8>(F, l, 1, Mg, rep_ == 0 && !last, modc + 2 * DM); }
        }
        SEAM(pb + 6);

        for (int rep_ = 0; rep_ < REPS(8); ++rep_) { if (rep_) GRID_BAR();
        if (PHON(8) && IN(pb + 7)) {
            pg8::Gemm g{(const pg8::bf16_t*)(F.ws + WS_H), (const pg8::bf16_t*)(wl + WL_F1), Mg, F2, DM, DM}; pg8::StaticOrder S; S.init(Mg, F2, F.G, (int)blockIdx.x);
            pg8::EpiSwiglu E{(pg8::bf16_t*)(F.ws + WS_FH)};
            pg8::gemm_phase<pg8::EpiSwiglu, pg8::StaticOrder, true, true>(F.lds, g, S, E);
        }
        }
        SEAM(pb + 7);

        for (int rep_ = 0; rep_ < REPS(9); ++rep_) { if (rep_) GRID_BAR();
        if (PHON(9) && IN(pb + 8)) {
            pg8::Gemm g{(const pg8::bf16_t*)(F.ws + WS_FH), (const pg8::bf16_t*)(wl + WL_F2), SEQ, DM, FHID, FHID}; pg8::StaticOrder S; S.init(SEQ, DM, F.G, (int)blockIdx.x);
            pg8::EpiResid E{rep_ ? (float*)(F.ws + WS_END) : F.out, rep_ ? (float*)(F.ws + WS_END) + (size_t)SEQ * DM : (float*)(F.ws + WS_XC), modl + 5 * DM, modc + 5 * DM};
            pg8::gemm_phase<pg8::EpiResid, pg8::StaticOrder, true, true>(F.lds, g, S, E);
            if (!last) {
                pg8::Gemm gc{(const pg8::bf16_t*)(F.ws + WS_FH), (const pg8::bf16_t*)(wl + WL_F2), MT, DM, 512, FHID}; pg8::SplitKOrder SC{32, DM / 256, 11, 512, F.G, (int)blockIdx.x};
                pg8::EpiSlab EC{(float*)(F.ws + WS_SLAB), 512};
                pg8::gemm_phase<pg8::EpiSlab, pg8::SplitKOrder, true, true>(F.lds, gc, SC, EC);
            }
        }
        }
        SEAM(pb + 8);
    }

    if (PHON(10) && IN(N_PHASES - 1)) { FRESH(); final_norm_phase(F); }
#undef IN
#undef SEAM
}

extern "C" void kernel_launch(void* const* d_in, const int* in_sizes, int n_in, void* d_out, int out_size, void* d_ws, size_t ws_size, hipStream_t stream) {
    static int grid = 0;
    if (grid == 0) {
        if (n_in != 25 || out_size != SEQ * DM || ws_size < WS_NEED) { fprintf(stderr, "kernel_launch: unexpected problem (n_in %d, out %d, ws %zu, need %zu)\n", n_in, out_size, ws_size, (size_t)WS_NEED); grid = -1; return; }
        int dev = 0, cus = 0, per_cu = 0;
        if (hipGetDevice(&dev) != hipSuccess || hipDeviceGetAttribute(&cus, hipDeviceAttributeMultiprocessorCount, dev) != hipSuccess) { grid = -1; return; }
        if (hipFuncSetAttribute((const void*)mk_fwd, hipFuncAttributeMaxDynamicSharedMemorySize, LDS_BYTES) != hipSuccess) { fprintf(stderr, "kernel_launch: hipFuncSetAttribute failed\n"); grid = -1; return; }
        if (hipOccupancyMaxActiveBlocksPerMultiprocessor(&per_cu, (const void*)mk_fwd, NWAVES * 64, LDS_BYTES) != hipSuccess || per_cu < 1) fprintf(stderr, "kernel_launch: occupancy query reports %d\n", per_cu);
        (void)hipGetLastError();
        grid = cus;
    }
    if (grid < 0) return;
    (void)hipMemsetAsync((char*)d_ws + WS_CTL, 0, CTL_ZERO_BYTES, stream);
    Args a{};
    for (int i = 0; i < 25; ++i) a.in[i] = (const float*)d_in[i];
    a.out = (float*)d_out; a.ws = (unsigned char*)d_ws;
#if MK_ONE_LAUNCH
    a.ph_lo = 0; a.ph_hi = N_PHASES;
    hipLaunchKernelGGL(mk_fwd, dim3(grid), dim3(NWAVES * 64), LDS_BYTES, stream, a);
#else
    for (int p = 0; p < N_PHASES; ++p) { a.ph_lo = p; a.ph_hi = p + 1; hipLaunchKernelGGL(mk_fwd, dim3(grid), dim3(NWAVES * 64), LDS_BYTES, stream, a); }
#endif
}
```

Measured before the change: 6.568 ms.

## Restructure attention to workgroup LDS tiles, rewrite RG-LRU scan, defer weight conversion

Attention now runs as workgroup-level items. K/V tiles of 64 keys are staged in a swizzled LDS ring shared by the waves, replacing per-wave global K loads and V copies, and each step does two score MFMAs. The RG-LRU scan becomes a two-pass tile scan that uses MFMA-computed gates and a carry fold, replacing the serial per-channel loops. Weight transpose and bf16 conversion for layers after the first can move into idle blocks during the scan-final phase when the grid is large, and the transpose loads become vectorized. These changes bring more synchronisation and LDS pressure, and add some risk to correctness.

Result: faster. 6.249 ms (-4.9%).

```diff
diff --git a/kernel.hip b/kernel.hip
--- a/kernel.hip
+++ b/kernel.hip
@@ -446,8 +446,11 @@
 }
 
 __device__ __forceinline__ void transpose_item(const float* W, int ldw, int k0, int n0, bf16* dst, int ldt, LAS float* scr, int lane) {
-#pragma unroll 8
-    for (int i = 0; i < 32; ++i) { const int kk = 2 * i + (lane >> 5); scr[kk * 33 + (lane & 31)] = W[(size_t)(k0 + kk) * ldw + n0 + (lane & 31)]; }
+    { f32x4 v[8]; const int c4 = lane & 7;
+#pragma unroll
+      for (int i = 0; i < 8; ++i) v[i] = *(const f32x4*)(W + (size_t)(k0 + 8 * i + (lane >> 3)) * ldw + n0 + 4 * c4);
+#pragma unroll
+      for (int i = 0; i < 8; ++i) { LAS float* d = scr + (8 * i + (lane >> 3)) * 33 + 4 * c4; d[0] = v[i][0]; d[1] = v[i][1]; d[2] = v[i][2]; d[3] = v[i][3]; } }
     LDS_WAIT(); asm volatile("" ::: "memory");
     const int c = lane & 7;
 #pragma unroll
@@ -457,7 +460,32 @@
     LDS_WAIT(); asm volatile("" ::: "memory");
 }
 
-__device__ __forceinline__ void p0_prologue(Frame& F) {
+__device__ __forceinline__ void convert_layer(Frame& F, int l, int gw, int ngw) {
+    LAS float* scr = (LAS float*)(F.lds + F.wave * 16384);
+    constexpr int I_IN = (DM / 64) * (INC / 32), I_BR = 4 * (BW / 64) * (DM / 32), I_OUT = (DM / 64) * (DM / 32), I_F1 = (DM / 64) * (F2 / 32), I_F2 = (FHID / 64) * (DM / 32);
+    constexpr int PER_L = I_IN + I_BR + I_OUT + I_F1 + I_F2;
+    unsigned char* wl = F.ws + WS_W + (size_t)l * WL_STRIDE;
+    for (int it = gw; it < PER_L; it += ngw) {
+        int r = it;
+        if (r < I_IN) { const int nblk = INC / 32, kb = r / nblk, nb = r % nblk;
+            transpose_item(F.ka->in[I_WIN] + (size_t)l * DM * INC, INC, 64 * kb, 32 * nb, (bf16*)(wl + WL_IN) + (size_t)(32 * nb) * DM + 64 * kb, DM, scr, F.lane); continue; }
+        r -= I_IN;
+        if (r < I_BR) { const int per = (BW / 64) * (DM / 32), k = r / per, rr = r % per, nblk = DM / 32, kb = rr / nblk, nb = rr % nblk;
+            transpose_item(F.ka->in[I_WBR] + (size_t)(l * 4 + k) * BW * DM, DM, 64 * kb, 32 * nb, (bf16*)(wl + WL_BR) + (size_t)(32 * nb) * DM + k * BW + 64 * kb, DM, scr, F.lane); continue; }
+        r -= I_BR;
+        if (r < I_OUT) { const int nblk = DM / 32, kb = r / nblk, nb = r % nblk;
+            transpose_item(F.ka->in[I_WOUT] + (size_t)l * DM * DM, DM, 64 * kb, 32 * nb, (bf16*)(wl + WL_OUT) + (size_t)(32 * nb) * DM + 64 * kb, DM, scr, F.lane); continue; }
+        r -= I_OUT;
+        if (r < I_F1) { const int nblk = F2 / 32, kb = r / nblk, nb = r % nblk; const int n0 = 32 * nb;
+            const int j = n0 < FHID ? n0 : n0 - FHID; const int drow = (j >> 7) * 256 + (n0 < FHID ? 0 : 128) + (j & 127);
+            transpose_item(F.ka->in[I_WF1] + (size_t)l * DM * F2, F2, 64 * kb, n0, (bf16*)(wl + WL_F1) + (size_t)drow * DM + 64 * kb, DM, scr, F.lane); continue; }
+        r -= I_F1;
+        { const int nblk = DM / 32, kb = r / nblk, nb = r % nblk;
+            transpose_item(F.ka->in[I_WF2] + (size_t)l * FHID * DM, DM, 64 * kb, 32 * nb, (bf16*)(wl + WL_F2) + (size_t)(32 * nb) * FHID + 64 * kb, FHID, scr, F.lane); }
+    }
+}
+
+__device__ __forceinline__ void p0_prologue(Frame& F, int nconv) {
     const int gw = blockIdx.x * NWAVES + F.wave, NGW = F.G * NWAVES;
     const int gt = blockIdx.x * (NWAVES * 64) + F.tid, NGT = F.G * NWAVES * 64;
     if (gt < 2048) {
@@ -499,39 +527,18 @@
             __syncthreads();
         }
     }
+    __syncthreads();
     {
         LAS float* scr = (LAS float*)(F.lds + F.wave * 16384);
-        constexpr int I_IN = (DM / 64) * (INC / 32), I_BR = 4 * (BW / 64) * (DM / 32), I_OUT = (DM / 64) * (DM / 32), I_F1 = (DM / 64) * (F2 / 32), I_F2 = (FHID / 64) * (DM / 32);
-        constexpr int PER_L = I_IN + I_BR + I_OUT + I_F1 + I_F2, I_GW = 64 * 8;
-        constexpr int NITEMS = DEPTH * PER_L + I_GW;
-        for (int it = gw; it < NITEMS; it += NGW) {
-            if (it >= DEPTH * PER_L) {
-                const int r = it - DEPTH * PER_L, mi = r >> 3, sub = r & 7, kb = sub >> 2, nb = sub & 3;
-                const int blk = mi & 3, map = (mi >> 2) & 1, ld = mi >> 3;
-                const float* W = (map ? F.ka->in[I_CWX] : F.ka->in[I_CWA]) + (size_t)(ld * 4 + blk) * 16384;
-                bf16* dst = (bf16*)(F.ws + WS_GW) + (size_t)mi * 16384 + (size_t)(32 * nb) * 128 + 64 * kb;
-                transpose_item(W, 128, 64 * kb, 32 * nb, dst, 128, scr, F.lane);
-                continue;
-            }
-            const int l = it / PER_L; int r = it % PER_L;
-            unsigned char* wl = F.ws + WS_W + (size_t)l * WL_STRIDE;
-            if (r < I_IN) { const int nblk = INC / 32, kb = r / nblk, nb = r % nblk;
-                transpose_item(F.ka->in[I_WIN] + (size_t)l * DM * INC, INC, 64 * kb, 32 * nb, (bf16*)(wl + WL_IN) + (size_t)(32 * nb) * DM + 64 * kb, DM, scr, F.lane); continue; }
-            r -= I_IN;
-            if (r < I_BR) { const int per = (BW / 64) * (DM / 32), k = r / per, rr = r % per, nblk = DM / 32, kb = rr / nblk, nb = rr % nblk;
-                transpose_item(F.ka->in[I_WBR] + (size_t)(l * 4 + k) * BW * DM, DM, 64 * kb, 32 * nb, (bf16*)(wl + WL_BR) + (size_t)(32 * nb) * DM + k * BW + 64 * kb, DM, scr, F.lane); continue; }
-            r -= I_BR;
-            if (r < I_OUT) { const int nblk = DM / 32, kb = r / nblk, nb = r % nblk;
-                transpose_item(F.ka->in[I_WOUT] + (size_t)l * DM * DM, DM, 64 * kb, 32 * nb, (bf16*)(wl + WL_OUT) + (size_t)(32 * nb) * DM + 64 * kb, DM, scr, F.lane); continue; }
-            r -= I_OUT;
-            if (r < I_F1) { const int nblk = F2 / 32, kb = r / nblk, nb = r % nblk; const int n0 = 32 * nb;
-                const int j = n0 < FHID ? n0 : n0 - FHID; const int drow = (j >> 7) * 256 + (n0 < FHID ? 0 : 128) + (j & 127);
-                transpose_item(F.ka->in[I_WF1] + (size_t)l * DM * F2, F2, 64 * kb, n0, (bf16*)(wl + WL_F1) + (size_t)drow * DM + 64 * kb, DM, scr, F.lane); continue; }
-            r -= I_F1;
-            { const int nblk = DM / 32, kb = r / nblk, nb = r % nblk;
-                transpose_item(F.ka->in[I_WF2] + (size_t)l * FHID * DM, DM, 64 * kb, 32 * nb, (bf16*)(wl + WL_F2) + (size_t)(32 * nb) * FHID + 64 * kb, FHID, scr, F.lane); }
-        }
-    }
+        for (int r = gw; r < 64 * 8; r += NGW) {
+            const int mi = r >> 3, sub = r & 7, kb = sub >> 2, nb = sub & 3;
+            const int blk = mi & 3, map = (mi >> 2) & 1, ld = mi >> 3;
+            const float* W = (map ? F.ka->in[I_CWX] : F.ka->in[I_CWA]) + (size_t)(ld * 4 + blk) * 16384;
+            bf16* dst = (bf16*)(F.ws + WS_GW) + (size_t)mi * 16384 + (size_t)(32 * nb) * 128 + 64 * kb;
+            transpose_item(W, 128, 64 * kb, 32 * nb, dst, 128, scr, F.lane);
+        }
+    }
+    for (int l = 0; l < nconv; ++l) convert_layer(F, l, gw, NGW);
 }
 
 template <int NS> __device__ __forceinline__ void norm_phase(Frame& F, int l, int which, int nrows, bool pend, const float* pgate) {
@@ -587,58 +594,60 @@
 typedef short v4i16_t __attribute__((ext_vector_type(4)));
 __device__ __forceinline__ s16x4 tr_read(LAS unsigned char* p) { return __builtin_bit_cast(s16x4, __builtin_amdgcn_ds_read_tr16_b64_v4i16((LAS v4i16_t*)p)); }
 __device__ __forceinline__ unsigned cvtpk(float lo, float hi) { return pg8::cvt_pk_bf16(lo, hi); }
-
-constexpr int VPITCH = 144;
-constexpr int ATT_WAVE_LDS = 32 * VPITCH + 1920;
+#define WG_BAR() do { asm volatile("s_waitcnt lgkmcnt(0)" ::: "memory"); __builtin_amdgcn_s_barrier(); asm volatile("" ::: "memory"); } while (0)
+
+constexpr int KVP = 128;
+constexpr int KV_TILE = 64 * KVP, KV_BUF = 2 * KV_TILE;
+constexpr int ATT_NB = 6, ATT_D = 4;
+constexpr int ATT_TAB_OFF = ATT_NB * KV_BUF;
 constexpr float ATT_SCALE = 0.125f;
 constexpr float NEG_BIG = -1.0e30f;
 
 struct AttnState { f32x16 o0, o1; float m, l; };
 template <class ScoreFn>
-__device__ __forceinline__ void attn_keytile(AttnState& st, const bf16x8 (&qf)[4], const bf16* Kp, const bf16* Vp, LAS unsigned char* vlds, int lane, const ScoreFn& sf) {
+__device__ __forceinline__ void attn_step(AttnState& st, const bf16x8 (&qf)[4], LAS unsigned char* kb, LAS unsigned char* vb, int lane, const ScoreFn& sf) {
     const int r = lane & 31, h = lane >> 5;
-    bf16x8 kf[4];
-#pragma unroll
-    for (int ds = 0; ds < 4; ++ds) kf[ds] = *(const bf16x8*)(Kp + (size_t)r * ZC + 16 * ds + 8 * h);
-    {
-        const bf16* vsrc = Vp + (size_t)(lane >> 1) * ZC + (lane & 1) * 32;
-        const v4u a0 = *(const v4u*)(vsrc), a1 = *(const v4u*)(vsrc + 8), a2 = *(const v4u*)(vsrc + 16), a3 = *(const v4u*)(vsrc + 24);
-        LAS v4u* dst = (LAS v4u*)(vlds + (lane >> 1) * VPITCH + (lane & 1) * 64);
-        dst[0] = a0; dst[1] = a1; dst[2] = a2; dst[3] = a3;
-    }
-    f32x16 s;
-#pragma unroll
-    for (int i = 0; i < 16; ++i) s[i] = 0.f;
-#pragma unroll
-    for (int ds = 0; ds < 4; ++ds) s = MFMA32(kf[ds], qf[ds], s);
+    f32x16 s0, s1;
+#pragma unroll
+    for (int i = 0; i < 16; ++i) { s0[i] = 0.f; s1[i] = 0.f; }
+    LAS unsigned char* kp = kb + r * KVP; const int kx = (h ^ (r & 7)) << 4;
+#pragma unroll
+    for (int ds = 0; ds < 4; ++ds) {
+        const bf16x8 k0 = *(const LAS bf16x8*)(kp + (kx ^ (ds << 5))), k1 = *(const LAS bf16x8*)(kp + 32 * KVP + (kx ^ (ds << 5)));
+        s0 = MFMA32(k0, qf[ds], s0); s1 = MFMA32(k1, qf[ds], s1);
+    }
     float mt = NEG_BIG;
-#pragma unroll
-    for (int i = 0; i < 16; ++i) { s[i] = sf(s[i], crow(i, h), r); mt = fmaxf(mt, s[i]); }
+    __builtin_amdgcn_sched_barrier(0);
+#pragma unroll
+    for (int i = 0; i < 16; ++i) { s0[i] = sf(s0[i], crow(i, h), r); mt = fmaxf(mt, s0[i]); if ((i & 7) == 7) __builtin_amdgcn_sched_barrier(0); }
+#pragma unroll
+    for (int i = 0; i < 16; ++i) { s1[i] = sf(s1[i], 32 + crow(i, h), r); mt = fmaxf(mt, s1[i]); if ((i & 7) == 7) __builtin_amdgcn_sched_barrier(0); }
     mt = fmaxf(mt, __shfl_xor(mt, 32));
     const float mn = fmaxf(st.m, mt), alpha = __builtin_amdgcn_exp2f(st.m - mn);
     float ps = 0.f;
 #pragma unroll
-    for (int i = 0; i < 16; ++i) { s[i] = __builtin_amdgcn_exp2f(s[i] - mn); ps += s[i]; }
+    for (int i = 0; i < 16; ++i) { s0[i] = __builtin_amdgcn_exp2f(s0[i] - mn); s1[i] = __builtin_amdgcn_exp2f(s1[i] - mn); ps += s0[i] + s1[i]; }
     st.l = st.l * alpha + ps; st.m = mn;
 #pragma unroll
     for (int i = 0; i < 16; ++i) { st.o0[i] *= alpha; st.o1[i] *= alpha; }
-    v4u p0, p1;
-    p0.x = cvtpk(s[0], s[1]); p0.y = cvtpk(s[2], s[3]); p0.z = cvtpk(s[4], s[5]); p0.w = cvtpk(s[6], s[7]);
-    p1.x = cvtpk(s[8], s[9]); p1.y = cvtpk(s[10], s[11]); p1.z = cvtpk(s[12], s[13]); p1.w = cvtpk(s[14], s[15]);
-    const bf16x8 pf0 = __builtin_bit_cast(bf16x8, p0), pf1 = __builtin_bit_cast(bf16x8, p1);
-    asm volatile("" ::: "memory");
+    __builtin_amdgcn_sched_barrier(0);
+    v4u pw[4];
+    pw[0].x = cvtpk(s0[0], s0[1]); pw[0].y = cvtpk(s0[2], s0[3]); pw[0].z = cvtpk(s0[4], s0[5]); pw[0].w = cvtpk(s0[6], s0[7]);
+    pw[1].x = cvtpk(s0[8], s0[9]); pw[1].y = cvtpk(s0[10], s0[11]); pw[1].z = cvtpk(s0[12], s0[13]); pw[1].w = cvtpk(s0[14], s0[15]);
+    pw[2].x = cvtpk(s1[0], s1[1]); pw[2].y = cvtpk(s1[2], s1[3]); pw[2].z = cvtpk(s1[4], s1[5]); pw[2].w = cvtpk(s1[6], s1[7]);
+    pw[3].x = cvtpk(s1[8], s1[9]); pw[3].y = cvtpk(s1[10], s1[11]); pw[3].z = cvtpk(s1[12], s1[13]); pw[3].w = cvtpk(s1[14], s1[15]);
     const int i16 = lane & 15, q = i16 >> 2, p = i16 & 3, dhalf = (lane >> 4) & 1;
-    LAS unsigned char* vb = vlds + (4 * h + q) * VPITCH + (16 * dhalf + 4 * p) * 2;
-#pragma unroll
-    for (int dt = 0; dt < 2; ++dt) {
-        const s16x4 lo0 = tr_read(vb + dt * 64), hi0 = tr_read(vb + 8 * VPITCH + dt * 64);
-        const s16x4 lo1 = tr_read(vb + 16 * VPITCH + dt * 64), hi1 = tr_read(vb + 24 * VPITCH + dt * 64);
-        const bf16x8 v0 = (bf16x8){lo0[0], lo0[1], lo0[2], lo0[3], hi0[0], hi0[1], hi0[2], hi0[3]};
-        const bf16x8 v1 = (bf16x8){lo1[0], lo1[1], lo1[2], lo1[3], hi1[0], hi1[1], hi1[2], hi1[3]};
-        if (dt == 0) { st.o0 = MFMA32(v0, pf0, st.o0); st.o0 = MFMA32(v1, pf1, st.o0); }
-        else         { st.o1 = MFMA32(v0, pf0, st.o1); st.o1 = MFMA32(v1, pf1, st.o1); }
-    }
-    asm volatile("" ::: "memory");
+    LAS unsigned char* vrow = vb + (4 * h + q) * KVP + (p & 1) * 8;
+    LAS unsigned char* vp0 = vrow + (((2 * dhalf + (p >> 1)) ^ (4 * h + q)) << 4); LAS unsigned char* vp1 = vrow + (((4 + 2 * dhalf + (p >> 1)) ^ (4 * h + q)) << 4);
+#pragma unroll
+    for (int ks = 0; ks < 4; ++ks) {
+        const s16x4 l0 = tr_read(vp0 + (16 * ks) * KVP), h0 = tr_read(vp0 + (16 * ks + 8) * KVP);
+        const s16x4 l1 = tr_read(vp1 + (16 * ks) * KVP), h1 = tr_read(vp1 + (16 * ks + 8) * KVP);
+        const bf16x8 v0 = (bf16x8){l0[0], l0[1], l0[2], l0[3], h0[0], h0[1], h0[2], h0[3]};
+        const bf16x8 v1 = (bf16x8){l1[0], l1[1], l1[2], l1[3], h1[0], h1[1], h1[2], h1[3]};
+        const bf16x8 pf = __builtin_bit_cast(bf16x8, pw[ks]);
+        st.o0 = MFMA32(v0, pf, st.o0); st.o1 = MFMA32(v1, pf, st.o1);
+    }
 }
 __device__ __forceinline__ void attn_store(const AttnState& st, float linv, bf16* Op  , int lane) {
     const int r = lane & 31, h = lane >> 5;
@@ -651,17 +660,6 @@
         *(v2u*)(rowp + 8 * g) = w0; *(v2u*)(rowp + 32 + 8 * g) = w1;
     }
 }
-__device__ __forceinline__ void attn_init(AttnState& st) {
-#pragma unroll
-    for (int i = 0; i < 16; ++i) { st.o0[i] = 0.f; st.o1[i] = 0.f; }
-    st.m = NEG_BIG; st.l = 0.f;
-}
-__device__ __forceinline__ void load_q(bf16x8 (&qf)[4], const bf16* Qp, int lane) {
-    const int r = lane & 31, h = lane >> 5;
-#pragma unroll
-    for (int ds = 0; ds < 4; ++ds) qf[ds] = *(const bf16x8*)(Qp + (size_t)r * ZC + 16 * ds + 8 * h);
-}
-
 struct ScorePlain { __device__ __forceinline__ float operator()(float s, int, int) const { return s * (ATT_SCALE * LOG2E); } };
 struct ScoreWin {
     int dk;
@@ -669,52 +667,73 @@
 };
 struct ScoreNb {
     const LAS float* tab;
-    int kc0, cq0, dr;
-    __device__ __forceinline__ float operator()(float s, int krow, int qr) const {
-        const int ck = kc0 + krow, cq = cq0 + qr; int cs = cq - 8; cs = cs < 0 ? 0 : (cs > 48 ? 48 : cs);
+    int cq0, dr;
+    __device__ __forceinline__ float operator()(float s, int ck, int qr) const {
+        const int cq = cq0 + qr; int cs = cq - 8; cs = cs < 0 ? 0 : (cs > 48 ? 48 : cs);
         int dc = ck - cq + 15; dc = dc < 0 ? 0 : (dc > 30 ? 30 : dc);
         const float b = tab[dr * 31 + dc];
         return (ck >= cs && ck < cs + 16) ? (s * ATT_SCALE + b) * LOG2E : NEG_BIG;
     }
 };
 
-__device__ __forceinline__ void attn_item(Frame& F, int l, int idx, int nqt, LAS unsigned char* wlds) {
-    const int lane = F.lane;
+template <bool ISB>
+__device__ __forceinline__ void attn_wg_item(Frame& F, int l, int idx) {
+    const int lane = F.lane, w = F.wave, tid = F.tid;
     const bf16* Z = (const bf16*)(F.ws + WS_Z); bf16* BR = (bf16*)(F.ws + WS_BR);
-    const bool isB = idx >= nqt * 8; if (isB) idx -= nqt * 8;
-    const int qt = idx >> 3, hq = idx & 7;
-    const bool lat = qt < 256; const int qrow0 = lat ? 32 * qt : SEQ + 32 * (qt - 256);
-    AttnState st; attn_init(st); bf16x8 qf[4];
-    if (!isB) {
-        const int hk = hq >> 2;
-        load_q(qf, Z + (size_t)qrow0 * ZC + ZC_QA + hq * 64, lane);
-        const bf16* Kc = Z + ZC_KA + hk * 64; const bf16* Vc = Z + ZC_VA + hk * 64;
-        if (lat) {
-            const int p0 = qrow0; int klo = p0 - 128; if (klo < 0) klo = 0; int khi = p0 + 160; if (khi > SEQ) khi = SEQ;
-            for (int k0 = klo; k0 < khi; k0 += 32) { ScoreWin sf{k0 - p0}; attn_keytile(st, qf, Kc + (size_t)k0 * ZC, Vc + (size_t)k0 * ZC, wlds, lane, sf); }
-        }
-        for (int j = 0; j < 8; ++j) { ScorePlain sf; const size_t kr = (size_t)(SEQ + 32 * j) * ZC; attn_keytile(st, qf, Kc + kr, Vc + kr, wlds, lane, sf); }
-        float lsum = st.l + __shfl_xor(st.l, 32);
-        lsum += __builtin_amdgcn_exp2f(F.ka->in[I_ASINK][l * 8 + hq] * LOG2E - st.m);
-        attn_store(st, 1.0f / lsum, BR + (size_t)qrow0 * DM + hq * 64, lane);
+    LAS unsigned char* ring = F.lds;
+    LAS float* tab = (LAS float*)(F.lds + ATT_TAB_OFF);
+    const bool lat = idx < 256; const int ix = lat ? idx : idx - 256;
+    int kcol, vcol, qcol, ocol, qrow0, nloc, krow_base, NS, sink_h = 0;
+    int r0 = 0, kmin = 0;
+    if (!ISB) {
+        const int hk = ix & 1, blk = ix >> 1, g = w >> 1, pt = w & 1, hq = hk * 4 + g; sink_h = hq;
+        kcol = ZC_KA + hk * 64; vcol = ZC_VA + hk * 64; qcol = ZC_QA + hq * 64; ocol = hq * 64;
+        if (lat) { const int p0 = 64 * blk; int klo = p0 - 128; if (klo < 0) klo = 0; int khi = p0 + 192; if (khi > SEQ) khi = SEQ; krow_base = klo; nloc = (khi - klo) >> 6; qrow0 = p0 + 32 * pt; }
+        else { krow_base = 0; nloc = 0; qrow0 = SEQ + 64 * blk + 32 * pt; }
     } else {
-        load_q(qf, Z + (size_t)qrow0 * ZC + ZC_QB + hq * 64, lane);
-        const bf16* Kc = Z + ZC_KB + hq * 64; const bf16* Vc = Z + ZC_VB + hq * 64;
-        if (lat) {
-            LAS float* tab = (LAS float*)(wlds + 32 * VPITCH);
-            const float* bsrc = F.ka->in[I_NBBIAS] + (size_t)(l * 8 + hq) * 465;
-            for (int i = lane; i < 465; i += 64) tab[i] = bsrc[i];
-            asm volatile("s_waitcnt lgkmcnt(0)" ::: "memory");
-            const int gr = qt >> 1, cq0 = (qt & 1) * 32; int kr0 = gr - 4; kr0 = kr0 < 0 ? 0 : (kr0 > 120 ? 120 : kr0);
-            for (int i = 0; i < 8; ++i) { const int kr = kr0 + i;
-#pragma unroll 1
-                for (int c = 0; c < 2; ++c) { const int kc0 = c ? (cq0 ^ 32) : cq0; ScoreNb sf{tab, kc0, cq0, kr - gr + 7};
-                    const size_t ko = (size_t)(kr * GRIDW + kc0) * ZC; attn_keytile(st, qf, Kc + ko, Vc + ko, wlds, lane, sf); } }
-        }
-        for (int j = 0; j < 8; ++j) { ScorePlain sf; const size_t kr = (size_t)(SEQ + 32 * j) * ZC; attn_keytile(st, qf, Kc + kr, Vc + kr, wlds, lane, sf); }
-        const float lsum = st.l + __shfl_xor(st.l, 32);
-        attn_store(st, 1.0f / lsum, BR + (size_t)qrow0 * DM + 512 + hq * 64, lane);
-    }
+        const int hb = lat ? (ix & 7) : ix;
+        kcol = ZC_KB + hb * 64; vcol = ZC_VB + hb * 64; qcol = ZC_QB + hb * 64; ocol = 512 + hb * 64;
+        if (lat) { const int rg = ix >> 3; r0 = 4 * rg; kmin = r0 - 4; kmin = kmin < 0 ? 0 : (kmin > 120 ? 120 : kmin); int kmax = r0 + 3 - 4; kmax = (kmax < 0 ? 0 : (kmax > 120 ? 120 : kmax)) + 7;
+            krow_base = kmin * GRIDW; nloc = kmax - kmin + 1; qrow0 = (r0 + (w >> 1)) * GRIDW + 32 * (w & 1);
+            const float* bsrc = F.ka->in[I_NBBIAS] + (size_t)(l * 8 + hb) * 465;
+            if (tid < 465) tab[tid] = bsrc[tid]; }
+        else { krow_base = 0; nloc = 0; qrow0 = SEQ + 32 * w; }
+    }
+    NS = nloc + 4;
+    bf16x8 qf[4];
+    { const bf16* Qp = Z + (size_t)(qrow0 + (lane & 31)) * ZC + qcol + 8 * (lane >> 5);
+#pragma unroll
+      for (int ds = 0; ds < 4; ++ds) qf[ds] = *(const bf16x8*)(Qp + 16 * ds); }
+    const int drow = 8 * w + (lane >> 3), dch = (lane & 7) ^ (lane >> 3);
+    const bf16* gk = Z + (size_t)drow * ZC + kcol + 8 * dch; const bf16* gv = Z + (size_t)drow * ZC + vcol + 8 * dch;
+    LAS unsigned char* dk0 = ring + w * 1024;
+#define TILE_ROW(s) ((s) < nloc ? krow_base + 64 * (s) : SEQ + 64 * ((s) - nloc))
+#define ATT_DMA(t) do { const int t_ = (t) < NS ? (t) : NS - 1; const size_t ro_ = (size_t)TILE_ROW(t_) * ZC; LAS unsigned char* d_ = dk0 + ((t) % ATT_NB) * KV_BUF; \
+        __builtin_amdgcn_global_load_lds((const unsigned*)(gk + ro_), (LAS unsigned*)d_, 16, 0, 0); __builtin_amdgcn_global_load_lds((const unsigned*)(gv + ro_), (LAS unsigned*)(d_ + KV_TILE), 16, 0, 0); } while (0)
+    AttnState st;
+#pragma unroll
+    for (int i = 0; i < 16; ++i) { st.o0[i] = 0.f; st.o1[i] = 0.f; }
+    st.m = NEG_BIG; st.l = 0.f;
+#pragma unroll
+    for (int t = 0; t < ATT_D; ++t) ATT_DMA(t);
+    for (int s = 0; s < NS; ++s) {
+        ATT_DMA(s + ATT_D);
+        asm volatile("s_waitcnt vmcnt(8)" ::: "memory");
+        WG_BAR();
+        LAS unsigned char* cur = ring + (s % ATT_NB) * KV_BUF;
+        if (s >= nloc) { ScorePlain sf; attn_step(st, qf, cur, cur + KV_TILE, lane, sf); }
+        else if (!ISB) { int dkv = krow_base + 64 * s - qrow0; asm volatile("" : "+v"(dkv)); ScoreWin sf{dkv}; attn_step(st, qf, cur, cur + KV_TILE, lane, sf); }
+        else { const int gr = r0 + (w >> 1); int kr0 = gr - 4; kr0 = kr0 < 0 ? 0 : (kr0 > 120 ? 120 : kr0); const int kr = kmin + s;
+            if (kr >= kr0 && kr < kr0 + 8) { int cq0v = 32 * (w & 1); asm volatile("" : "+v"(cq0v));
+                ScoreNb sf{tab, cq0v, kr - gr + 7}; attn_step(st, qf, cur, cur + KV_TILE, lane, sf); } }
+    }
+    asm volatile("s_waitcnt vmcnt(0)" ::: "memory");
+    WG_BAR();
+#undef ATT_DMA
+#undef TILE_ROW
+    float lsum = st.l + __shfl_xor(st.l, 32);
+    if (!ISB) lsum += __builtin_amdgcn_exp2f(F.ka->in[I_ASINK][l * 8 + sink_h] * LOG2E - st.m);
+    attn_store(st, 1.0f / lsum, BR + (size_t)qrow0 * DM + ocol, lane);
 }
 
 __device__ __forceinline__ void dconv_phase(Frame& F, int l, int nrows) {
@@ -743,91 +762,161 @@
 
 __device__ __forceinline__ float gelu_tanh(float x) { const float z = 0.7978845608028654f * (x + 0.044715f * x * x * x); const float e = __expf(2.0f * z); return 0.5f * x * (1.0f + (1.0f - 2.0f * __builtin_amdgcn_rcpf(e + 1.0f))); }
 constexpr int UB_PITCH = 1040;
-__device__ __forceinline__ void scan_gate_item(Frame& F, int l, int c) {
+constexpr int SC_U32 = 0, SC_UB = 65536, SC_CARRY = SC_UB + 32 * UB_PITCH;
+__device__ __forceinline__ void scan_utile(Frame& F, int l, int row0, int lo, int hi) {
     const bf16* Z = (const bf16*)(F.ws + WS_Z);
-    float* AB = (float*)(F.ws + WS_AB);
+    LAS float* U32 = (LAS float*)(F.lds + SC_U32); LAS unsigned char* Ub = F.lds + SC_UB;
+    const int ch = F.tid;
+    const float* cw = F.ka->in[I_CCONVW] + (size_t)l * 4 * 512; const float w0 = cw[ch], w1 = cw[512 + ch], w2 = cw[1024 + ch], w3 = cw[1536 + ch], cb = F.ka->in[I_CCONVB][l * 512 + ch];
+    const bf16* xp = Z + ZC_XR + ch;
+    float xv[35];
+#pragma unroll
+    for (int t = 0; t < 35; ++t) { const int rr = row0 - 2 + t; xv[t] = (rr >= lo && rr < hi) ? bf1(xp[(size_t)rr * ZC]) : 0.f; }
+#pragma unroll
+    for (int tt = 0; tt < 32; ++tt) { const float u = cb + w0 * xv[tt] + w1 * xv[tt + 1] + w2 * xv[tt + 2] + w3 * xv[tt + 3];
+        U32[tt * 512 + ch] = u; *(LAS bf16*)(Ub + tt * UB_PITCH + ch * 2) = (bf16)f2bf(u); }
+}
+__device__ __forceinline__ void scan_gates(Frame& F, int l, int dir, int n, int g, const bf16x8 (&af)[8], f32x16& a, f32x16& b) {
+    const int lane = F.lane, r = lane & 31, h = lane >> 5;
+    const LAS float* U32 = (const LAS float*)(F.lds + SC_U32);
+    const bf16* GWa = (const bf16*)(F.ws + WS_GW) + (size_t)((((l * 2 + dir) * 2 + 0) * 4 + n)) * 16384; const bf16* GWx = GWa + (size_t)4 * 16384;
+    const bf16* wa = GWa + (size_t)(32 * g + r) * 128 + 8 * h; const bf16* wx = GWx + (size_t)(32 * g + r) * 128 + 8 * h;
+    f32x16 pa, px;
+#pragma unroll
+    for (int i = 0; i < 16; ++i) { pa[i] = 0.f; px[i] = 0.f; }
+    __builtin_amdgcn_sched_barrier(0);
+#pragma unroll
+    for (int kk = 0; kk < 8; ++kk) { pa = MFMA32(af[kk], *(const bf16x8*)(wa + 16 * kk), pa); px = MFMA32(af[kk], *(const bf16x8*)(wx + 16 * kk), px); }
+    __builtin_amdgcn_sched_barrier(0);
+    const int ch = n * 128 + 32 * g + r, pidx = (l * 2 + dir) * 512 + ch;
+    const float ba = F.ka->in[I_CBA][pidx], bx = F.ka->in[I_CBX][pidx], lam = F.ka->in[I_CLAM][pidx];
+    const float sp = log1pf(__expf(-lam));
+#pragma unroll
+    for (int i = 0; i < 16; ++i) { const int tt = crow(i, h);
+        const float rr = sigm(pa[i] + ba), ii = sigm(px[i] + bx), la = -8.0f * rr * sp;
+        const float av = __expf(la); a[i] = av; b[i] = __builtin_amdgcn_sqrtf(fmaxf(fmaf(-av, av, 1.0f), 0.f)) * (ii * U32[tt * 512 + ch]); }
+    __builtin_amdgcn_sched_barrier(0);
+}
+struct TileComp { float fA[4], fB[4], sA[4], sB[4]; };
+__device__ __forceinline__ void tile_comp(const f32x16& a, const f32x16& b, int h, bool bwd, TileComp& T) {
+#pragma unroll
+    for (int q = 0; q < 4; ++q) {
+        const float a0 = a[4 * q], a1 = a[4 * q + 1], a2 = a[4 * q + 2], a3 = a[4 * q + 3], b0 = b[4 * q], b1 = b[4 * q + 1], b2 = b[4 * q + 2], b3 = b[4 * q + 3];
+        const float GA = (a0 * a1) * (a2 * a3);
+        const float GB = bwd ? ((b3 * a2 + b2) * a1 + b1) * a0 + b0 : ((b0 * a1 + b1) * a2 + b2) * a3 + b3;
+        const float OA = __shfl_xor(GA, 32), OB = __shfl_xor(GB, 32);
+        const bool mine_first = bwd ? (h == 1) : (h == 0);
+        T.fA[q] = mine_first ? GA : OA; T.fB[q] = mine_first ? GB : OB; T.sA[q] = mine_first ? OA : GA; T.sB[q] = mine_first ? OB : GB;
+    }
+}
+__device__ __forceinline__ void tile_total(const TileComp& T, bool bwd, float& P, float& S) {
+    P = 1.f; S = 0.f;
+#pragma unroll
+    for (int qq = 0; qq < 4; ++qq) { const int q = bwd ? 3 - qq : qq; S = (S * T.fA[q] + T.fB[q]) * T.sA[q] + T.sB[q]; P = (P * T.fA[q]) * T.sA[q]; }
+}
+__device__ __forceinline__ void tile_scan(const f32x16& a, const f32x16& b, const TileComp& T, int h, bool bwd, float& hv, f32x16& y) {
+    const bool mine_first = bwd ? (h == 1) : (h == 0);
+#pragma unroll
+    for (int qq = 0; qq < 4; ++qq) { const int q = bwd ? 3 - qq : qq;
+        const float mid = T.fA[q] * hv + T.fB[q];
+        float x = mine_first ? hv : mid;
+#pragma unroll
+        for (int ee = 0; ee < 4; ++ee) { const int e = bwd ? 3 - ee : ee; x = a[4 * q + e] * x + b[4 * q + e]; y[4 * q + e] += x; }
+        hv = T.sA[q] * mid + T.sB[q];
+    }
+}
+__device__ __forceinline__ void scan_pass1_item(Frame& F, int l, int c) {
     float* PS = (float*)(F.ws + WS_PS);
-    LAS float* U32 = (LAS float*)F.lds;
-    LAS unsigned char* Ub = F.lds + 65536;
-    const int row_c = 64 * c;
-    const int lo = row_c < SEQ ? 0 : SEQ, hi = row_c < SEQ ? SEQ : MT;
-    const int lane = F.lane, r = lane & 31, h = lane >> 5;
+    float* PSS = PS + (size_t)2 * 132 * 512 * 2;
+    LAS unsigned char* Ub = F.lds + SC_UB;
+    const int row_c = 64 * c, lo = row_c < SEQ ? 0 : SEQ, hi = row_c < SEQ ? SEQ : MT;
+    const int lane = F.lane, r = lane & 31, h = lane >> 5, n = F.wave & 3, gp = F.wave >> 2;
+    float cP[2][2], cS[2][2];
+#pragma unroll
     for (int sub = 0; sub < 2; ++sub) {
-        const int row0 = row_c + 32 * sub;
-        {
-            const int ch = F.tid;
-            const float* cw = F.ka->in[I_CCONVW] + (size_t)l * 4 * 512; const float w0 = cw[ch], w1 = cw[512 + ch], w2 = cw[1024 + ch], w3 = cw[1536 + ch], cb = F.ka->in[I_CCONVB][l * 512 + ch];
-            const bf16* xp = Z + ZC_XR + ch;
-            float xm2 = (row0 - 2 >= lo) ? bf1(xp[(size_t)(row0 - 2) * ZC]) : 0.f, xm1 = (row0 - 1 >= lo) ? bf1(xp[(size_t)(row0 - 1) * ZC]) : 0.f, x0 = bf1(xp[(size_t)row0 * ZC]);
-#pragma unroll 4
-            for (int tt = 0; tt < 32; ++tt) { const int rp = row0 + tt + 1; const float xp1 = (rp < hi) ? bf1(xp[(size_t)rp * ZC]) : 0.f;
-                const float u = cb + w0 * xm2 + w1 * xm1 + w2 * x0 + w3 * xp1;
-                U32[tt * 512 + ch] = u; *(LAS bf16*)(Ub + tt * UB_PITCH + ch * 2) = (bf16)f2bf(u);
-                xm2 = xm1; xm1 = x0; x0 = xp1; }
-        }
-        __syncthreads();
-        {
-            const int dir = F.wave >> 2, n = F.wave & 3;
-            bf16x8 af[8];
-#pragma unroll
-            for (int kk = 0; kk < 8; ++kk) af[kk] = *(const LAS bf16x8*)(Ub + r * UB_PITCH + (n * 128 + 16 * kk + 8 * h) * 2);
-            const bf16* GWa = (const bf16*)(F.ws + WS_GW) + (size_t)((((l * 2 + dir) * 2 + 0) * 4 + n)) * 16384;
-            const bf16* GWx = GWa + (size_t)4 * 16384;
-            float* Ao = AB + ((size_t)(dir * 2 + 0) * MT + row0) * 512; float* Bo = AB + ((size_t)(dir * 2 + 1) * MT + row0) * 512;
-#pragma unroll 1
-            for (int g = 0; g < 4; ++g) {
-                f32x16 pa, px;
-#pragma unroll
-                for (int i = 0; i < 16; ++i) { pa[i] = 0.f; px[i] = 0.f; }
-                const bf16* wa = GWa + (size_t)(32 * g + r) * 128 + 8 * h; const bf16* wx = GWx + (size_t)(32 * g + r) * 128 + 8 * h;
-#pragma unroll
-                for (int kk = 0; kk < 8; ++kk) { pa = MFMA32(af[kk], *(const bf16x8*)(wa + 16 * kk), pa); px = MFMA32(af[kk], *(const bf16x8*)(wx + 16 * kk), px); }
-                const int ch = n * 128 + 32 * g + r, pidx = (l * 2 + dir) * 512 + ch;
-                const float ba = F.ka->in[I_CBA][pidx], bx = F.ka->in[I_CBX][pidx], lam = F.ka->in[I_CLAM][pidx];
-                const float sp = log1pf(__expf(-lam));
-#pragma unroll
-                for (int i = 0; i < 16; ++i) { const int tt = crow(i, h);
-                    const float rr = sigm(pa[i] + ba), ii = sigm(px[i] + bx), la = -8.0f * rr * sp;
-                    const float a = __expf(la), b = sqrtf(-expm1f(2.0f * la)) * (ii * U32[tt * 512 + ch]);
-                    Ao[(size_t)tt * 512 + ch] = a; Bo[(size_t)tt * 512 + ch] = b; }
+        scan_utile(F, l, row_c + 32 * sub, lo, hi);
+        WG_BAR();
+        bf16x8 af[8];
+#pragma unroll
+        for (int kk = 0; kk < 8; ++kk) af[kk] = *(const LAS bf16x8*)(Ub + r * UB_PITCH + (n * 128 + 16 * kk + 8 * h) * 2);
+#pragma unroll
+        for (int gl = 0; gl < 2; ++gl)
+#pragma unroll
+            for (int dir = 0; dir < 2; ++dir) {
+                f32x16 a, b; scan_gates(F, l, dir, n, 2 * gp + gl, af, a, b);
+                TileComp T; tile_comp(a, b, h, dir == 1, T);
+                float P, S; tile_total(T, dir == 1, P, S);
+                const int ch = n * 128 + 32 * (2 * gp + gl) + r;
+                if (h == 0) *(float2*)(PSS + ((size_t)(dir * 264 + 2 * c + sub) * 512 + ch) * 2) = make_float2(P, S);
+                if (sub == 0) { cP[gl][dir] = P; cS[gl][dir] = S; }
+                else { float Pc, Sc;
+                    if (dir == 0) { Pc = cP[gl][dir] * P; Sc = cS[gl][dir] * P + S; } else { Pc = P * cP[gl][dir]; Sc = S * cP[gl][dir] + cS[gl][dir]; }
+                    if (h == 0) *(float2*)(PS + ((size_t)(dir * 132 + c) * 512 + ch) * 2) = make_float2(Pc, Sc); }
             }
-        }
-        asm volatile("s_waitcnt vmcnt(0)" ::: "memory");
-        __syncthreads();
-    }
+        WG_BAR();
+    }
+}
+template <class IdxFn> __device__ __forceinline__ float fold_ps(const float* PSd, int ch, int n, const IdxFn& idx) {
+    float hv = 0.f;
+    for (int k0 = 0; k0 < n; k0 += 48) { float2 t[48];
+#pragma unroll
+        for (int j = 0; j < 48; ++j) { const int k = (k0 + j < n) ? k0 + j : n - 1; t[j] = *(const float2*)(PSd + ((size_t)idx(k) * 512 + ch) * 2); }
+#pragma unroll
+        for (int j = 0; j < 48; ++j) if (k0 + j < n) hv = t[j].x * hv + t[j].y;
+    }
+    return hv;
+}
+struct IdxFwd { __device__ __forceinline__ int operator()(int k) const { return k < 4 ? 128 + k : k - 4; } };
+struct IdxBwd { __device__ __forceinline__ int operator()(int k) const { return k < 4 ? 131 - k : 127 - (k - 4); } };
+__device__ __forceinline__ void scan_pass2_item(Frame& F, int l, int c) {
+    const bf16* Z = (const bf16*)(F.ws + WS_Z); bf16* BR = (bf16*)(F.ws + WS_BR);
+    const float* PS = (const float*)(F.ws + WS_PS); const float* PSS = PS + (size_t)2 * 132 * 512 * 2;
+    LAS unsigned char* Ub = F.lds + SC_UB; LAS float* CAR = (LAS float*)(F.lds + SC_CARRY);
+    const int row_c = 64 * c, lo = row_c < SEQ ? 0 : SEQ, hi = row_c < SEQ ? SEQ : MT;
+    const int lane = F.lane, r = lane & 31, h = lane >> 5, n = F.wave & 3, gp = F.wave >> 2;
     {
         const int ch = F.tid;
-        const float* Af = AB + ((size_t)0 * MT + row_c) * 512 + ch; const float* Bf = AB + ((size_t)1 * MT + row_c) * 512 + ch;
-        const float* Abk = AB + ((size_t)2 * MT + row_c) * 512 + ch; const float* Bbk = AB + ((size_t)3 * MT + row_c) * 512 + ch;
-        float P = 1.f, S = 0.f;
-#pragma unroll 8
-        for (int t = 0; t < 64; ++t) { const float a = Af[(size_t)t * 512], b = Bf[(size_t)t * 512]; S = a * S + b; P *= a; }
-        PS[((size_t)(0 * 132 + c) * 512 + ch) * 2] = P; PS[((size_t)(0 * 132 + c) * 512 + ch) * 2 + 1] = S;
-        P = 1.f; S = 0.f;
-#pragma unroll 8
-        for (int t = 63; t >= 0; --t) { const float a = Abk[(size_t)t * 512], b = Bbk[(size_t)t * 512]; S = a * S + b; P *= a; }
-        PS[((size_t)(1 * 132 + c) * 512 + ch) * 2] = P; PS[((size_t)(1 * 132 + c) * 512 + ch) * 2 + 1] = S;
-    }
-    __syncthreads();
-}
-__device__ __forceinline__ void scan_final_item(Frame& F, int c) {
-    const bf16* Z = (const bf16*)(F.ws + WS_Z); bf16* BR = (bf16*)(F.ws + WS_BR);
-    const float* AB = (const float*)(F.ws + WS_AB); const float* PS = (const float*)(F.ws + WS_PS);
-    LAS float* HF = (LAS float*)F.lds;
-    const int ch = F.tid, row_c = 64 * c;
-    float hf = 0.f, hb = 0.f;
-    { const int nbefore = c >= 128 ? c - 128 : c + 4;
-      for (int k = 0; k < nbefore; ++k) { const int cc = k < 4 ? 128 + k : k - 4; const float2 ps = *(const float2*)(PS + ((size_t)(0 * 132 + cc) * 512 + ch) * 2); hf = ps.x * hf + ps.y; } }
-    { const int nbefore = c >= 128 ? 131 - c : 4 + (127 - c);
-      for (int k = 0; k < nbefore; ++k) { const int cc = k < 4 ? 131 - k : 127 - (k - 4); const float2 ps = *(const float2*)(PS + ((size_t)(1 * 132 + cc) * 512 + ch) * 2); hb = ps.x * hb + ps.y; } }
-    const float* Af = AB + ((size_t)0 * MT + row_c) * 512 + ch; const float* Bf = AB + ((size_t)1 * MT + row_c) * 512 + ch;
-    const float* Abk = AB + ((size_t)2 * MT + row_c) * 512 + ch; const float* Bbk = AB + ((size_t)3 * MT + row_c) * 512 + ch;
-#pragma unroll 8
-    for (int t = 0; t < 64; ++t) { hf = Af[(size_t)t * 512] * hf + Bf[(size_t)t * 512]; HF[t * 512 + ch] = hf; }
-#pragma unroll 8
-    for (int t = 63; t >= 0; --t) { hb = Abk[(size_t)t * 512] * hb + Bbk[(size_t)t * 512];
-        const float gr = bf1(Z[(size_t)(row_c + t) * ZC + ZC_GR + ch]);
-        BR[(size_t)(row_c + t) * DM + 1024 + ch] = (bf16)f2bf((HF[t * 512 + ch] + hb) * gelu_tanh(gr)); }
+        const int nf = c >= 128 ? c - 128 : c + 4, nb = c >= 128 ? 131 - c : 4 + (127 - c);
+        CAR[ch] = fold_ps(PS, ch, nf, IdxFwd());
+        CAR[512 + ch] = fold_ps(PS + (size_t)132 * 512 * 2, ch, nb, IdxBwd());
+    }
+    float hvf[2], hvb0[2], hvb1[2];
+#pragma unroll
+    for (int sub = 0; sub < 2; ++sub) {
+        scan_utile(F, l, row_c + 32 * sub, lo, hi);
+        WG_BAR();
+        if (sub == 0) {
+#pragma unroll
+            for (int gl = 0; gl < 2; ++gl) { const int ch = n * 128 + 32 * (2 * gp + gl) + r;
+                hvf[gl] = CAR[ch]; hvb1[gl] = CAR[512 + ch];
+                const float2 t = *(const float2*)(PSS + ((size_t)(1 * 264 + 2 * c + 1) * 512 + ch) * 2);
+                hvb0[gl] = t.x * hvb1[gl] + t.y; }
+        }
+        bf16x8 af[8];
+#pragma unroll
+        for (int kk = 0; kk < 8; ++kk) af[kk] = *(const LAS bf16x8*)(Ub + r * UB_PITCH + (n * 128 + 16 * kk + 8 * h) * 2);
+#pragma unroll
+        for (int gl = 0; gl < 2; ++gl) {
+            const int ch = n * 128 + 32 * (2 * gp + gl) + r;
+            f32x16 y;
+#pragma unroll
+            for (int i = 0; i < 16; ++i) y[i] = 0.f;
+            { f32x16 a, b; scan_gates(F, l, 0, n, 2 * gp + gl, af, a, b); TileComp T; tile_comp(a, b, h, false, T); tile_scan(a, b, T, h, false, hvf[gl], y); }
+            { f32x16 a, b; scan_gates(F, l, 1, n, 2 * gp + gl, af, a, b); TileComp T; tile_comp(a, b, h, true, T); float hv = sub == 0 ? hvb0[gl] : hvb1[gl]; tile_scan(a, b, T, h, true, hv, y); }
+            const size_t rb = (size_t)(row_c + 32 * sub);
+            const bf16* zp = Z + (rb + 4 * h) * ZC + ZC_GR + ch; bf16* bp = BR + (rb + 4 * h) * DM + 1024 + ch;
+#pragma unroll
+            for (int q4 = 0; q4 < 4; ++q4) {
+                __builtin_amdgcn_sched_barrier(0);
+#pragma unroll
+                for (int e = 0; e < 4; ++e) { const int i = 4 * q4 + e, tt = e + 8 * q4;
+                    const float gr = bf1(zp[(size_t)tt * ZC]);
+                    bp[(size_t)tt * DM] = (bf16)f2bf(y[i] * gelu_tanh(gr)); }
+            }
+            __builtin_amdgcn_sched_barrier(0);
+        }
+        WG_BAR();
+    }
 }
 
 __global__ void __launch_bounds__(NWAVES * 64, 2) mk_fwd(Args args) {
@@ -849,6 +938,7 @@
 #define GRID_BAR() do { } while (0)
 #endif
     const int lo = args.ph_lo, hi = args.ph_hi;
+    const bool split_conv = F.G >= 200;
 #define IN(k) (lo <= (k) && (k) < hi)
 #ifndef PHMASK
 #define PHMASK 0x7ff
@@ -861,7 +951,7 @@
 #define FRESH() do { int t_ = threadIdx.x; asm volatile("" : "+v"(t_)); F.tid = t_; F.lane = t_ & 63; } while (0)
 #define SEAM(k) do { if (IN(k) && IN((k) + 1)) GRID_BAR(); } while (0)
 
-    for (int rep_ = 0; rep_ < REPS(0); ++rep_) { if (rep_) GRID_BAR(); if (PHON(0) && IN(0)) { FRESH(); p0_prologue(F); } }
+    for (int rep_ = 0; rep_ < REPS(0); ++rep_) { if (rep_) GRID_BAR(); if (PHON(0) && IN(0)) { FRESH(); p0_prologue(F, split_conv ? 1 : DEPTH); } }
     SEAM(0);
 
     for (int l = 0; l < DEPTH; ++l) {
@@ -888,17 +978,20 @@
         for (int rep_ = 0; rep_ < REPS(3); ++rep_) { if (rep_) GRID_BAR();
         if (PHON(3) && IN(pb + 2)) {
             FRESH(); __syncthreads();
-#ifndef MIXMASK
-#define MIXMASK 15
+#ifndef SUBREP
+#define SUBREP 0
 #endif
-            if (MIXMASK & 1) for (int c = blockIdx.x; c < 132; c += F.G) scan_gate_item(F, l, c);
+            for (int q_ = 0; q_ < ((SUBREP & 1) ? 2 : 1); ++q_)
+            for (int c = blockIdx.x; c < 132; c += F.G) scan_pass1_item(F, l, c);
+            FRESH(); __syncthreads();
+            for (int q_ = 0; q_ < ((SUBREP & 2) ? 2 : 1); ++q_)
+            for (int k = 0; k < 2; ++k) { const int it = k == 0 ? (int)blockIdx.x : 256 + (F.G - 1 - (int)blockIdx.x); if (k == 1 && (last || it >= 264)) break;
+                for (int i2 = it; i2 < (k == 0 ? 256 : 264); i2 += F.G) attn_wg_item<false>(F, l, i2); }
             FRESH();
-            __syncthreads();
-            const int nqt = last ? 256 : 264, nitems = 2 * nqt * 8;
-            const int gw = blockIdx.x * NWAVES + F.wave, NGW = F.G * NWAVES;
-            LAS unsigned char* wlds = F.lds + F.wave * ATT_WAVE_LDS;
-            for (int it = gw; it < nitems; it += NGW) { const bool isb = it >= nqt * 8; if ((MIXMASK & 2) && !isb) attn_item(F, l, it, nqt, wlds); if ((MIXMASK & 4) && isb) attn_item(F, l, it, nqt, wlds); }
-            FRESH(); if (MIXMASK & 8) dconv_phase(F, l, last ? SEQ : MT);
+            for (int q_ = 0; q_ < ((SUBREP & 4) ? 2 : 1); ++q_)
+            for (int k = 0; k < 2; ++k) { const int it = k == 0 ? (int)blockIdx.x : 256 + (F.G - 1 - (int)blockIdx.x); if (k == 1 && (last || it >= 264)) break;
+                for (int i2 = it; i2 < (k == 0 ? 256 : 264); i2 += F.G) attn_wg_item<true>(F, l, i2); }
+            FRESH(); for (int q_ = 0; q_ < ((SUBREP & 8) ? 2 : 1); ++q_) dconv_phase(F, l, last ? SEQ : MT);
         }
         }
         SEAM(pb + 2);
@@ -907,7 +1000,8 @@
         if (PHON(4) && IN(pb + 3)) {
             FRESH(); __syncthreads();
             const int nch = last ? 128 : 132;
-            for (int c = blockIdx.x; c < nch; c += F.G) { scan_final_item(F, c); __syncthreads(); }
+            for (int c = blockIdx.x; c < nch; c += F.G) scan_pass2_item(F, l, c);
+            if (split_conv && rep_ == 0 && l + 1 < DEPTH && (int)blockIdx.x >= 132) { FRESH(); convert_layer(F, l + 1, ((int)blockIdx.x - 132) * NWAVES + F.wave, (F.G - 132) * NWAVES); }
         }
         }
         SEAM(pb + 3);
```
